# Kernel tuning notes

Measured on AMD Instinct MI355X. Metric: run time of the kernel, lower is better.

## Reference

```python
"""One layer of a bidirectional hybrid encoder (parallel head groups, Hymba-style) applied to two request groups with the same weights.

Inputs:  x_prompt (BATCH, SEQ, D_MODEL), x_sample (DEC_BATCH, DEC_SEQ, D_MODEL), per-layer weights stacked on a leading DEPTH axis.
Outputs: (y_prompt (BATCH, SEQ, D_MODEL), y_sample (DEC_BATCH, DEC_SEQ, D_MODEL)).

Layer: x += W_out [ mLSTM_heads(n) ; GQA_heads(n) ],  n = RMSNorm(x), with one combined input projection
       x += W_down( silu(g) * a ),  [a; g] = DWConv3_centred(W_up RMSNorm(x))
Final RMSNorm.
"""
import jax, jax.numpy as jnp
from jax import lax
import numpy as np

D_MODEL = 1024
BATCH = 1
SEQ = 16384
DEPTH = 1
DEC_BATCH = 16
DEC_SEQ = 2048

HEAD_DIM = 64
M_HEADS = 8
M_WIDTH = M_HEADS * HEAD_DIM
A_HEADS = 8
A_KV_HEADS = 2
A_WIDTH = A_HEADS * HEAD_DIM
KV_WIDTH = A_KV_HEADS * HEAD_DIM
MIX_WIDTH = M_WIDTH + A_WIDTH
N_GATES = 4 * M_HEADS
IN_COLS = 4 * M_WIDTH + N_GATES + A_WIDTH + 2 * KV_WIDTH
D_FF = 2816
CONV_W = 3
GRID_W = 64
CHUNK = 64
Q_BLOCK = 128
ROPE_THETA = 10000.0
EPS = 1e-6


def rmsnorm(x, w):
    xf = x.astype(jnp.float32)
    y = xf * lax.rsqrt(jnp.mean(xf * xf, axis=-1, keepdims=True) + EPS)
    return (y * w.astype(jnp.float32)).astype(x.dtype)


def mlstm_scan(q, k, v, ig, fg):
    """Chunkwise-parallel stabilised mLSTM, one direction.
    q,k,v: (B,H,T,d) float32; ig, fg: (B,H,T) gate pre-activations. Returns (B,H,T,d)."""
    B, H, T, d = q.shape
    nc = T // CHUNK
    logf = jax.nn.log_sigmoid(fg)

    def to_chunks(a):
        a = a.reshape((B, H, nc, CHUNK) + a.shape[3:])
        return jnp.moveaxis(a, 2, 0)

    qc, kc, vc, ic, fc = (to_chunks(a) for a in (q, k, v, ig, logf))
    causal = jnp.tril(jnp.ones((CHUNK, CHUNK), dtype=bool))

    def step(carry, inp):
        C, n, m = carry
        qb, kb, vb, ib, fb = inp
        b = jnp.cumsum(fb, axis=-1)
        Dm = b[..., :, None] - b[..., None, :] + ib[..., None, :]
        Dm = jnp.where(causal, Dm, -jnp.inf)
        inter = b + m[..., None]
        m_t = jnp.maximum(inter, jnp.max(Dm, axis=-1))
        Dw = jnp.exp(Dm - m_t[..., None])
        iw = jnp.exp(inter - m_t)
        s = jnp.einsum('bhld,bhsd->bhls', qb, kb) * Dw
        num = iw[..., None] * jnp.einsum('bhld,bhde->bhle', qb, C) + jnp.einsum('bhls,bhse->bhle', s, vb)
        den = iw * jnp.einsum('bhld,bhd->bhl', qb, n) + jnp.sum(s, axis=-1)
        h = num / jnp.maximum(jnp.abs(den), jnp.exp(-m_t))[..., None]
        bL = b[..., -1]
        wend = bL[..., None] - b + ib
        m_new = jnp.maximum(bL + m, jnp.max(wend, axis=-1))
        dec = jnp.exp(bL + m - m_new)
        we = jnp.exp(wend - m_new[..., None])
        C_new = dec[..., None, None] * C + jnp.einsum('bhs,bhsd,bhse->bhde', we, kb, vb)
        n_new = dec[..., None] * n + jnp.einsum('bhs,bhsd->bhd', we, kb)
        return (C_new, n_new, m_new), h

    init = (jnp.zeros((B, H, d, d), jnp.float32), jnp.zeros((B, H, d), jnp.float32),
            jnp.zeros((B, H), jnp.float32))
    _, hs = lax.scan(step, init, (qc, kc, vc, ic, fc))
    return jnp.moveaxis(hs, 0, 2).reshape(B, H, T, d)


def mlstm_mixer(mq, mk, mv, mo, gates, b_gates, mh_norm_w):
    """Bidirectional mLSTM head group. mq,mk,mv,mo: (B,T,M_WIDTH); gates: (B,T,N_GATES)."""
    B, T, _ = mq.shape

    def heads(a):
        return a.reshape(B, T, M_HEADS, HEAD_DIM).transpose(0, 2, 1, 3).astype(jnp.float32)

    q = heads(mq)
    k = heads(mk) * (HEAD_DIM ** -0.5)
    v = heads(mv)
    g = (gates.astype(jnp.float32) + b_gates.astype(jnp.float32)).transpose(0, 2, 1)
    i_f, i_b, f_f, f_b = jnp.split(g, 4, axis=1)
    h_f = mlstm_scan(q, k, v, i_f, f_f)
    fl = lambda a: jnp.flip(a, axis=2)
    h_b = fl(mlstm_scan(fl(q), fl(k), fl(v), fl(i_b), fl(f_b)))
    h = h_f + h_b
    h = h * lax.rsqrt(jnp.mean(h * h, axis=-1, keepdims=True) + EPS)
    h = h * mh_norm_w.astype(jnp.float32).reshape(M_HEADS, 1, HEAD_DIM)
    h = h.transpose(0, 2, 1, 3).reshape(B, T, M_WIDTH)
    return (jax.nn.sigmoid(mo.astype(jnp.float32)) * h).astype(mq.dtype)


def axial_rope_tables(T):
    """cos/sin tables (T, HEAD_DIM): first half of dims rotate by row index, second half by column index."""
    rows = T // GRID_W
    row = jnp.repeat(jnp.arange(rows, dtype=jnp.float32), GRID_W)
    col = jnp.tile(jnp.arange(GRID_W, dtype=jnp.float32), rows)
    nf = HEAD_DIM // 4
    inv = ROPE_THETA ** (-jnp.arange(nf, dtype=jnp.float32) / nf)
    ar = row[:, None] * inv
    ac = col[:, None] * inv
    ang = jnp.concatenate([ar, ar, ac, ac], axis=-1)
    return jnp.cos(ang), jnp.sin(ang)


def apply_rope(x, cos, sin):
    x1r, x2r, x1c, x2c = jnp.split(x, 4, axis=-1)
    rot = jnp.concatenate([-x2r, x1r, -x2c, x1c], axis=-1)
    return (x.astype(jnp.float32) * cos + rot.astype(jnp.float32) * sin).astype(x.dtype)


def attention_mixer(aq, ak, av, q_norm_w, k_norm_w):
    """Bidirectional GQA with per-head RMS-normed q/k and 2-D axial rotary, swept in 128-query blocks."""
    B, T, _ = aq.shape
    G = A_HEADS // A_KV_HEADS
    q = rmsnorm(aq.reshape(B, T, A_KV_HEADS, G, HEAD_DIM), q_norm_w)
    k = rmsnorm(ak.reshape(B, T, A_KV_HEADS, HEAD_DIM), k_norm_w)
    v = av.reshape(B, T, A_KV_HEADS, HEAD_DIM)
    cos, sin = axial_rope_tables(T)
    q = apply_rope(q, cos[None, :, None, None], sin[None, :, None, None])
    k = apply_rope(k, cos[None, :, None], sin[None, :, None])
    nb = T // Q_BLOCK
    qb = q.reshape(B, nb, Q_BLOCK, A_KV_HEADS, G, HEAD_DIM).transpose(1, 0, 2, 3, 4, 5)
    scale = HEAD_DIM ** -0.5

    def block(qi):
        s = jnp.einsum('bqhgd,bkhd->bhgqk', qi, k).astype(jnp.float32) * scale
        p = jax.nn.softmax(s, axis=-1)
        return jnp.einsum('bhgqk,bkhd->bqhgd', p.astype(v.dtype), v)

    o = lax.map(block, qb)
    return o.transpose(1, 0, 2, 3, 4, 5).reshape(B, T, A_WIDTH)


def centred_dwconv(u, w, b):
    """Depthwise width-3 centred convolution over positions, zero padded. u: (B,T,C), w: (3,C)."""
    up = jnp.pad(u, ((0, 0), (1, 1), (0, 0)))
    return up[:, :-2] * w[0] + up[:, 1:-1] * w[1] + up[:, 2:] * w[2] + b


def encoder_layer(x, w_in, b_gates, mh_norm_w, q_norm_w, k_norm_w, w_out, norm1_w, norm2_w,
                  w_up, conv_w, conv_b, w_down):
    h = rmsnorm(x, norm1_w)
    p = h @ w_in
    cuts = np.cumsum([M_WIDTH, M_WIDTH, M_WIDTH, M_WIDTH, N_GATES, A_WIDTH, KV_WIDTH]).tolist()
    mq, mk, mv, mo, gates, aq, ak, av = jnp.split(p, cuts, axis=-1)
    m_out = mlstm_mixer(mq, mk, mv, mo, gates, b_gates, mh_norm_w)
    a_out = attention_mixer(aq, ak, av, q_norm_w, k_norm_w)
    x = x + jnp.concatenate([m_out, a_out], axis=-1) @ w_out
    h = rmsnorm(x, norm2_w)
    u = centred_dwconv(h @ w_up, conv_w, conv_b)
    a, g = jnp.split(u, 2, axis=-1)
    return x + (jax.nn.silu(g) * a) @ w_down


def run_trunk(x, w_in, b_gates, mh_norm_w, q_norm_w, k_norm_w, w_out, norm1_w, norm2_w,
              w_up, conv_w, conv_b, w_down, final_norm_w):
    for l in range(DEPTH):
        x = encoder_layer(x, w_in[l], b_gates[l], mh_norm_w[l], q_norm_w[l], k_norm_w[l], w_out[l],
                          norm1_w[l], norm2_w[l], w_up[l], conv_w[l], conv_b[l], w_down[l])
    return rmsnorm(x, final_norm_w)


def setup_inputs(seed: int = 0) -> dict:
    key = jax.random.key(seed)
    ks = jax.random.split(key, 20)
    nrm = jax.random.normal
    f32 = jnp.float32
    forget_bias = jnp.tile(jnp.linspace(3.0, 6.0, M_HEADS, dtype=f32), 2)
    b_gates = jnp.concatenate([
        0.1 * nrm(ks[0], (DEPTH, 2 * M_HEADS), f32),
        forget_bias[None] + 0.1 * nrm(ks[1], (DEPTH, 2 * M_HEADS), f32),
    ], axis=-1)
    conv_center = jnp.array([0.0, 1.0, 0.0], f32).reshape(1, 3, 1)
    return {
        "x_prompt": nrm(ks[2], (BATCH, SEQ, D_MODEL), f32),
        "x_sample": nrm(ks[3], (DEC_BATCH, DEC_SEQ, D_MODEL), f32),
        "w_in": nrm(ks[4], (DEPTH, D_MODEL, IN_COLS), f32) * D_MODEL ** -0.5,
        "b_gates": b_gates,
        "mh_norm_w": 1.0 + 0.05 * nrm(ks[5], (DEPTH, M_WIDTH), f32),
        "q_norm_w": 1.0 + 0.05 * nrm(ks[6], (DEPTH, HEAD_DIM), f32),
        "k_norm_w": 1.0 + 0.05 * nrm(ks[7], (DEPTH, HEAD_DIM), f32),
        "w_out": nrm(ks[8], (DEPTH, MIX_WIDTH, D_MODEL), f32) * MIX_WIDTH ** -0.5,
        "norm1_w": 1.0 + 0.05 * nrm(ks[9], (DEPTH, D_MODEL), f32),
        "norm2_w": 1.0 + 0.05 * nrm(ks[10], (DEPTH, D_MODEL), f32),
        "w_up": nrm(ks[11], (DEPTH, D_MODEL, 2 * D_FF), f32) * D_MODEL ** -0.5,
        "conv_w": conv_center + 0.3 * nrm(ks[12], (DEPTH, CONV_W, 2 * D_FF), f32),
        "conv_b": 0.01 * nrm(ks[13], (DEPTH, 2 * D_FF), f32),
        "w_down": nrm(ks[14], (DEPTH, D_FF, D_MODEL), f32) * D_FF ** -0.5,
        "final_norm_w": 1.0 + 0.05 * nrm(ks[15], (D_MODEL,), f32),
    }


def reference(x_prompt, x_sample, w_in, b_gates, mh_norm_w, q_norm_w, k_norm_w, w_out, norm1_w, norm2_w,
              w_up, conv_w, conv_b, w_down, final_norm_w):
    y_prompt = run_trunk(x_prompt, w_in, b_gates, mh_norm_w, q_norm_w, k_norm_w, w_out, norm1_w, norm2_w,
                         w_up, conv_w, conv_b, w_down, final_norm_w)
    y_sample = run_trunk(x_sample, w_in, b_gates, mh_norm_w, q_norm_w, k_norm_w, w_out, norm1_w, norm2_w,
                         w_up, conv_w, conv_b, w_down, final_norm_w)
    return (y_prompt, y_sample)
```

## Files before the change

### kernel.hip

```cpp
#define MK_FUSED 1
#include <hip/hip_runtime.h>
#include <hip/hip_bf16.h>
#include <cstdio>
#include <cstdint>
#include <cmath>
namespace pg8 {
#define PG8_LAS __attribute__((address_space(3)))
typedef unsigned short bf16_t;
typedef short bf16x8 __attribute__((ext_vector_type(8)));
typedef float f32x4 __attribute__((ext_vector_type(4)));
typedef unsigned u32x4 __attribute__((ext_vector_type(4)));
constexpr int BM = 256, BK = 64, HALF = 128, HTB = HALF * BK * 2  , STAGE_BYTES = 8 * HTB, NXCD = 8, WGM = 8;

__host__ __device__ __forceinline__ int lds_byte(int r, int c) { const int st = (r >> 4) * 2 + (c >> 5), rr = r & 15, cc = c & 31, ob = rr * 64 + cc * 2; return st * 1024 + (ob ^ (((ob >> 9) & 1) << 5)); }
__host__ __device__ __forceinline__ void stage_rc(int b, int& R, int& C) { const int st = b / 1024, sb = b % 1024, swz = sb ^ (((sb >> 9) & 1) << 5); R = (st >> 1) * 16 + swz / 64; C = (st & 1) * 32 + (swz % 64) / 2; }
__host__ __device__ __forceinline__ int perm32(int rho) { const int n = rho >> 4, i = rho & 15; return 8 * (i >> 2) + 4 * n + (i & 3); }

struct Unit { int pm, pn; };
struct Gemm { const bf16_t* A; const bf16_t* Bt; int M, N, K; };

struct StaticOrder {
    int nM, nN, nwg, G, c;
    __host__ __device__ void init(int M, int N, int G_, int c_) { nM = M / BM; nN = N / BM; nwg = nM * nN; G = G_; c = c_; }
    __host__ __device__ bool next(int i, Unit& u) const {
        const long L = (long)i * G + c; if (L >= nwg) return false;
        int wgid = (int)L; { const int q = nwg / NXCD, r = nwg % NXCD, xcd = wgid % NXCD, off = wgid / NXCD; wgid = (xcd < r ? xcd * (q + 1) : r * (q + 1) + (xcd - r) * q) + off; }
        const int nig = WGM * nN, gid = wgid / nig, fm = gid * WGM, gsz = (nM - fm) < WGM ? (nM - fm) : WGM;
        u.pm = fm + ((wgid % nig) % gsz); u.pn = (wgid % nig) / gsz; return true;
    }
    __device__ __forceinline__ void a_ready(const Unit&) const {}
    __device__ __forceinline__ void done(const Unit&) const {}
};

__device__ __forceinline__ unsigned cvt_pk_bf16(float lo, float hi) { unsigned r; asm volatile("v_cvt_pk_bf16_f32 %0, %1, %2" : "=v"(r) : "v"(lo), "v"(hi)); return r; }
typedef float f32x2 __attribute__((ext_vector_type(2)));
constexpr int T0_ROWS = 16384;
struct EpiIn {
    static constexpr bool PERM = true, AFTER_DRAIN = false;
    bf16_t *MIX, *MK, *MV, *MO, *KV; float* G; const float* bg;
    __device__ __forceinline__ void operator()(const f32x4 (&acc)[2][2][4][2], const Unit& u, int wr, int wc, int fr, int fq) const {
        const int row0 = u.pm * BM + wr * 64 + fr; const int pn = u.pn;
        if (pn == 11) {
            if (wc == 0) {
                const f32x4 b0 = *(const f32x4*)(bg + 8 * fq), b1 = *(const f32x4*)(bg + 8 * fq + 4);
#pragma unroll
                for (int ai = 0; ai < 2; ++ai)
#pragma unroll
                    for (int m = 0; m < 4; ++m) { float* gp = G + (size_t)(row0 + ai * HALF + m * 16) * 32 + 8 * fq;
                        *(f32x4*)gp = acc[ai][0][m][0] + b0; *(f32x4*)(gp + 4) = acc[ai][0][m][1] + b1; }
            }
            return;
        }
        bf16_t* base; int ldc; float sc = 1.f;
        if (pn < 2) { base = MIX + pn * 256; ldc = 1024; }
        else if (pn < 4) { base = MK + (pn - 2) * 256; ldc = 512; sc = 0.125f; }
        else if (pn < 6) { base = MV + (pn - 4) * 256; ldc = 512; }
        else if (pn < 8) { base = MO + (pn - 6) * 256; ldc = 512; }
        else if (pn < 10) { base = MIX + 512 + (pn - 8) * 256; ldc = 1024; }
        else { base = KV; ldc = 256; }
        const int col0 = wc * 32 + 8 * fq;
#pragma unroll
        for (int ai = 0; ai < 2; ++ai)
#pragma unroll
            for (int m = 0; m < 4; ++m) { bf16_t* rowp = base + (size_t)(row0 + ai * HALF + m * 16) * ldc + col0;
#pragma unroll
                for (int bj = 0; bj < 2; ++bj) { const f32x4 v0 = acc[ai][bj][m][0] * sc, v1 = acc[ai][bj][m][1] * sc;
                    u32x4 w; w.x = cvt_pk_bf16(v0[0], v0[1]); w.y = cvt_pk_bf16(v0[2], v0[3]); w.z = cvt_pk_bf16(v1[0], v1[1]); w.w = cvt_pk_bf16(v1[2], v1[3]);
                    *(u32x4*)(rowp + bj * HALF) = w; } }
    }
};
template <bool WRITE_B> struct EpiRes {
    static constexpr bool PERM = false, AFTER_DRAIN = false;
    const float* base0; const float* base1; float* out; bf16_t* xb; float* part; int row_off;
    __device__ __forceinline__ void operator()(const f32x4 (&acc)[2][2][4][2], const Unit& u, int wr, int wc, int fr, int fq) const {
        typedef unsigned u32x2v __attribute__((ext_vector_type(2)));
#pragma unroll
        for (int ai = 0; ai < 2; ++ai)
#pragma unroll
            for (int m = 0; m < 4; ++m) {
                const int r = row_off + u.pm * BM + ai * HALF + wr * 64 + m * 16 + fr;
                const float* brow = (r < T0_ROWS) ? base0 + (size_t)r * 1024 : base1 + (size_t)(r - T0_ROWS) * 1024;
                float ss = 0.f;
#pragma unroll
                for (int bj = 0; bj < 2; ++bj)
#pragma unroll
                    for (int n = 0; n < 2; ++n) { const int col = u.pn * BM + bj * HALF + wc * 32 + n * 16 + 4 * fq;
                        const f32x4 o = *(const f32x4*)(brow + col) + acc[ai][bj][m][n];
                        *(f32x4*)(out + (size_t)r * 1024 + col) = o; ss += (o[0] * o[0] + o[1] * o[1]) + (o[2] * o[2] + o[3] * o[3]);
                        if (WRITE_B) { u32x2v w; w.x = cvt_pk_bf16(o[0], o[1]); w.y = cvt_pk_bf16(o[2], o[3]); *(u32x2v*)(xb + (size_t)r * 1024 + col) = w; } }
                ss += __shfl_xor(ss, 16); ss += __shfl_xor(ss, 32);
                if (fq == 0) part[(size_t)r * 16 + u.pn * 4 + wc] = ss;
            }
    }
};
struct EpiUp {
    static constexpr bool PERM = true, AFTER_DRAIN = false;
    bf16_t* U; const float* part; int row_off; int ldu;
    __device__ __forceinline__ void operator()(const f32x4 (&acc)[2][2][4][2], const Unit& u, int wr, int wc, int fr, int fq) const {
        const int col0 = u.pn * BM + wc * 32 + 8 * fq;
#pragma unroll
        for (int ai = 0; ai < 2; ++ai)
#pragma unroll
            for (int m = 0; m < 4; ++m) { const int rl = u.pm * BM + ai * HALF + wr * 64 + m * 16 + fr;
                const f32x4* pp = (const f32x4*)(part + (size_t)(row_off + rl) * 16); const f32x4 a = pp[0], b = pp[1], c = pp[2], d = pp[3];
                const float ss = ((a[0] + a[1]) + (a[2] + a[3])) + ((b[0] + b[1]) + (b[2] + b[3])) + ((c[0] + c[1]) + (c[2] + c[3])) + ((d[0] + d[1]) + (d[2] + d[3]));
                const float rinv = 1.0f / sqrtf(ss * (1.0f / 1024.0f) + 1e-6f);
                bf16_t* rowp = U + (size_t)rl * ldu + col0;
#pragma unroll
                for (int bj = 0; bj < 2; ++bj) { const f32x4 v0 = acc[ai][bj][m][0] * rinv, v1 = acc[ai][bj][m][1] * rinv;
                    u32x4 w; w.x = cvt_pk_bf16(v0[0], v0[1]); w.y = cvt_pk_bf16(v0[2], v0[3]); w.z = cvt_pk_bf16(v1[0], v1[1]); w.w = cvt_pk_bf16(v1[2], v1[3]);
                    *(u32x4*)(rowp + bj * HALF) = w; } }
    }
};

template <class Epi, class Sched, bool ALIGN_EPI = false, bool SP2 = false>
__device__ __forceinline__ void gemm_phase(PG8_LAS unsigned char* lds, const Gemm g, const Sched& S, const Epi& E) {
    const int tid = threadIdx.x, wid = __builtin_amdgcn_readfirstlane(tid >> 6), lane = tid & 63, wr = wid >> 2, wc = wid & 3, fr = lane & 15, fq = lane >> 4;
    const int K = g.K, nt = K / BK;
    unsigned voffA[2], voffB[2];
#pragma unroll
    for (int i = 0; i < 2; ++i) { int R, C; stage_rc(tid * 16 + i * 8192, R, C); const int Rb = Epi::PERM ? ((R & ~31) + perm32(R & 31)) : R;
        voffA[i] = (unsigned)(R * K + C) * 2u; voffB[i] = (unsigned)(Rb * K + C) * 2u; }
    const size_t kstep = (size_t)(BK * 2);
    const size_t hstep = (size_t)HALF * K * 2;
    const size_t tstep = 2 * hstep;
    const unsigned ldsw = (unsigned)wid * 1024u;
    const int aoff = lds_byte(wr * 64 + fr, fq * 8), boff = lds_byte(wc * 32 + fr, fq * 8);
#define PG8_SA(b, h) (((b) * 2 + (h)) * HTB)
#define PG8_SB(b, h) ((4 + (b) * 2 + (h)) * HTB)
#define PG8_STAGE(bufoff, gbase, voff) do { _Pragma("unroll") for (int _i = 0; _i < 2; ++_i) \
        __builtin_amdgcn_global_load_lds((const unsigned*)((const char*)(gbase) + (voff)[_i]), (PG8_LAS unsigned*)(lds + (bufoff) + ldsw + _i * 8192), 16, 0, 0); } while (0)
#define PG8_LDA(dst, b, h) do { _Pragma("unroll") for (int m = 0; m < 4; ++m) _Pragma("unroll") for (int k = 0; k < 2; ++k) dst[m][k] = *(const PG8_LAS bf16x8*)(lds + PG8_SA(b, h) + aoff + m * 2048 + k * 1024); } while (0)
#define PG8_LDB(dst, b, h) do { _Pragma("unroll") for (int n = 0; n < 2; ++n) _Pragma("unroll") for (int k = 0; k < 2; ++k) dst[n][k] = *(const PG8_LAS bf16x8*)(lds + PG8_SB(b, h) + boff + n * 2048 + k * 1024); } while (0)
#define PG8_MMA(ai, bj, At, Bt) do { __builtin_amdgcn_s_setprio(1); _Pragma("unroll") for (int m = 0; m < 4; ++m) _Pragma("unroll") for (int n = 0; n < 2; ++n) _Pragma("unroll") for (int k = 0; k < 2; ++k) \
        acc[ai][bj][m][n] = __builtin_amdgcn_mfma_f32_16x16x32_bf16(Bt[n][k], At[m][k], acc[ai][bj][m][n], 0, 0, 0); __builtin_amdgcn_s_setprio(0); } while (0)
#define PG8_WAIT_V(n) asm volatile("s_waitcnt vmcnt(" #n ")" ::: "memory")
#define PG8_WAIT_L(n) asm volatile("s_waitcnt lgkmcnt(" #n ")" ::: "memory")
#define PG8_BAR __builtin_amdgcn_s_barrier()
#define PG8_SCHED __builtin_amdgcn_sched_barrier(0)
    Unit cur, nxt; int ui = 0;
    if (!S.next(0, cur)) return;
    f32x4 acc[2][2][4][2];
#pragma unroll
    for (int a = 0; a < 2; ++a)
#pragma unroll
        for (int b = 0; b < 2; ++b)
#pragma unroll
            for (int m = 0; m < 4; ++m)
#pragma unroll
                for (int n = 0; n < 2; ++n) acc[a][b][m][n] = (f32x4){0.f, 0.f, 0.f, 0.f};
    bf16x8 At[4][2], B0[2][2], B1[2][2];
    const char* cA = (const char*)g.A + (size_t)cur.pm * tstep; const char* cB = (const char*)g.Bt + (size_t)cur.pn * tstep;
    S.a_ready(cur);
    if constexpr (SP2) {
        PG8_STAGE(PG8_SB(0, 0), cB, voffB); PG8_STAGE(PG8_SB(0, 1), cB + hstep, voffB); PG8_STAGE(PG8_SA(0, 0), cA, voffA); PG8_STAGE(PG8_SA(0, 1), cA + hstep, voffA);
        if (wr == 1) PG8_BAR;
        PG8_WAIT_V(2); PG8_BAR;
        PG8_STAGE(PG8_SB(1, 0), cB + kstep, voffB); PG8_STAGE(PG8_SA(1, 0), cA + kstep, voffA); PG8_STAGE(PG8_SB(1, 1), cB + hstep + kstep, voffB);
        PG8_WAIT_V(6); PG8_BAR;
    } else {
        PG8_STAGE(PG8_SB(0, 0), cB, voffB); PG8_STAGE(PG8_SA(0, 0), cA, voffA); PG8_STAGE(PG8_SB(0, 1), cB + hstep, voffB); PG8_STAGE(PG8_SA(0, 1), cA + hstep, voffA);
        if (wr == 1) PG8_BAR;
        PG8_WAIT_V(4); PG8_BAR;
        PG8_STAGE(PG8_SB(1, 0), cB + kstep, voffB); PG8_STAGE(PG8_SA(1, 0), cA + kstep, voffA); PG8_STAGE(PG8_SB(1, 1), cB + hstep + kstep, voffB);
        PG8_WAIT_V(6); PG8_BAR;
    }
    for (;;) {
        const bool has_next = S.next(ui + 1, nxt);
        const char* nA = has_next ? (const char*)g.A + (size_t)nxt.pm * tstep : cA; const char* nB = has_next ? (const char*)g.Bt + (size_t)nxt.pn * tstep : cB;
        for (int t = 0; t < nt; t += 2) {
            const bool last = (t == nt - 2);
            const char* a1 = cA + (size_t)(t + 1) * kstep;
            const char* a2 = last ? nA : cA + (size_t)(t + 2) * kstep; const char* b2 = last ? nB : cB + (size_t)(t + 2) * kstep;
            const char* a3 = a2 + kstep; const char* b3 = b2 + kstep;
            if (last && has_next) S.a_ready(nxt);
            if constexpr (SP2) {
            PG8_LDB(B0, 0, 0); PG8_LDB(B1, 0, 1); PG8_SCHED; PG8_LDA(At, 0, 0); PG8_STAGE(PG8_SA(1, 1), a1 + hstep, voffA);
            PG8_WAIT_V(8); PG8_WAIT_L(0); PG8_BAR; PG8_MMA(0, 0, At, B0); PG8_MMA(0, 1, At, B1); PG8_BAR; PG8_SCHED;
            PG8_LDA(At, 0, 1); PG8_STAGE(PG8_SB(0, 0), b2, voffB); PG8_STAGE(PG8_SB(0, 1), b2 + hstep, voffB); PG8_STAGE(PG8_SA(0, 0), a2, voffA);
            PG8_WAIT_V(8); PG8_WAIT_L(0); PG8_BAR; PG8_MMA(1, 0, At, B0); PG8_MMA(1, 1, At, B1); PG8_BAR; PG8_SCHED;
            PG8_LDB(B0, 1, 0); PG8_LDB(B1, 1, 1); PG8_SCHED; PG8_LDA(At, 1, 0); PG8_STAGE(PG8_SA(0, 1), a2 + hstep, voffA);
            PG8_WAIT_V(8); PG8_WAIT_L(0); PG8_BAR; PG8_MMA(0, 0, At, B0); PG8_MMA(0, 1, At, B1); PG8_BAR; PG8_SCHED;
            PG8_LDA(At, 1, 1); PG8_STAGE(PG8_SB(1, 0), b3, voffB); PG8_STAGE(PG8_SB(1, 1), b3 + hstep, voffB); PG8_STAGE(PG8_SA(1, 0), a3, voffA);
            PG8_WAIT_V(8); PG8_WAIT_L(0); PG8_BAR; PG8_MMA(1, 0, At, B0); PG8_MMA(1, 1, At, B1); PG8_BAR; PG8_SCHED;
            } else {
            PG8_LDB(B0, 0, 0); PG8_SCHED; PG8_LDA(At, 0, 0); PG8_STAGE(PG8_SA(1, 1), a1 + hstep, voffA);
            PG8_WAIT_L(8); PG8_BAR; PG8_WAIT_L(0); PG8_MMA(0, 0, At, B0); PG8_BAR; PG8_SCHED;
            PG8_LDB(B1, 0, 1); PG8_STAGE(PG8_SB(0, 0), b2, voffB);
            PG8_BAR; PG8_WAIT_L(0); PG8_MMA(0, 1, At, B1); PG8_BAR;
            PG8_LDA(At, 0, 1); PG8_STAGE(PG8_SA(0, 0), a2, voffA);
            PG8_BAR; PG8_WAIT_L(0); PG8_MMA(1, 0, At, B0); PG8_BAR; PG8_SCHED;
            PG8_STAGE(PG8_SB(0, 1), b2 + hstep, voffB);
            PG8_WAIT_V(6); PG8_BAR; PG8_MMA(1, 1, At, B1); PG8_BAR;
            PG8_LDB(B0, 1, 0); PG8_SCHED; PG8_LDA(At, 1, 0); PG8_STAGE(PG8_SA(0, 1), a2 + hstep, voffA);
            PG8_WAIT_L(8); PG8_BAR; PG8_WAIT_L(0); PG8_MMA(0, 0, At, B0); PG8_BAR; PG8_SCHED;
            PG8_LDB(B1, 1, 1); PG8_STAGE(PG8_SB(1, 0), b3, voffB);
            PG8_BAR; PG8_WAIT_L(0); PG8_MMA(0, 1, At, B1); PG8_BAR;
            PG8_LDA(At, 1, 1); PG8_STAGE(PG8_SA(1, 0), a3, voffA);
            PG8_BAR; PG8_WAIT_L(0); PG8_MMA(1, 0, At, B0); PG8_BAR; PG8_SCHED;
            PG8_STAGE(PG8_SB(1, 1), b3 + hstep, voffB);
            PG8_WAIT_V(6); PG8_BAR; PG8_MMA(1, 1, At, B1); PG8_BAR;
            }
        }
        if constexpr (ALIGN_EPI) { if (wr == 0) PG8_BAR; }
        if constexpr (!Epi::AFTER_DRAIN) { E(acc, cur, wr, wc, fr, fq); S.done(cur); }
        if (!has_next) break;
#pragma unroll
        for (int a = 0; a < 2; ++a)
#pragma unroll
            for (int b = 0; b < 2; ++b)
#pragma unroll
                for (int m = 0; m < 4; ++m)
#pragma unroll
                    for (int n = 0; n < 2; ++n) acc[a][b][m][n] = (f32x4){0.f, 0.f, 0.f, 0.f};
        cur = nxt; cA = nA; cB = nB; ++ui;
        if constexpr (ALIGN_EPI) { if (wr == 1) PG8_BAR; }
    }
    PG8_WAIT_V(0);
    if constexpr (!ALIGN_EPI) { if (wr == 0) PG8_BAR; }
    PG8_BAR;
    if constexpr (Epi::AFTER_DRAIN) { E.fused(acc, cur, wr, wc, fr, fq, lds, wid, lane); S.done(cur); }
#undef PG8_SA
#undef PG8_SB
#undef PG8_STAGE
#undef PG8_LDA
#undef PG8_LDB
#undef PG8_MMA
#undef PG8_WAIT_V
#undef PG8_WAIT_L
#undef PG8_BAR
#undef PG8_SCHED
}
}

namespace attn_body {
using bf16=__hip_bfloat16;
using bf16x8=__attribute__((ext_vector_type(8)))short;
using s16x4=__attribute__((ext_vector_type(4)))short;
using f32x16=__attribute__((ext_vector_type(16)))float;
using u32x4=__attribute__((ext_vector_type(4)))unsigned;
constexpr int D=64,QP=1024,KVP=256;
constexpr int NW=8,QBLK=32,QB=QBLK*NW,KVBLK=64;
constexpr int ATTN_UNIT_ROWS=QB;
__device__ __forceinline__ int crow(int r,int hi){return (r&3)+8*(r>>2)+4*hi;}
#define SBAR() __builtin_amdgcn_sched_barrier(0)
__device__ __forceinline__ void cmask(f32x16&p0,f32x16&p1,int jb,int qrel,int hi){
  const float NEG=-INFINITY; int kb=64*jb+4*hi;
  #pragma unroll
  for(int r=0;r<16;++r){int kv=kb+(r&3)+8*(r>>2); if(kv>qrel)p0[r]=NEG; if(kv+32>qrel)p1[r]=NEG;}
}

constexpr int NSLOT=3, SLOTB=8192;
constexpr int LDS_K=0, LDS_V=NSLOT*SLOTB, LDS_WS=2*NSLOT*SLOTB, LDS_OST=LDS_WS+NW*64*4, LDS_BYTES=LDS_OST+NW*4096;
constexpr float C2=0.125f*1.4426950408889634f;
__device__ __forceinline__ void glds16(const void*gsrc,unsigned lds_dst){unsigned keep;
  asm volatile("s_mov_b32 %0, m0\n\ts_mov_b32 m0, %2\n\ts_nop 0\n\tglobal_load_lds_dwordx4 %1, off\n\ts_mov_b32 m0, %0":"=&s"(keep):"v"(gsrc),"s"(lds_dst):"memory");}
__device__ __forceinline__ float max3f(float a,float b,float c){float r;asm("v_max3_f32 %0, %1, %2, %3":"=v"(r):"v"(a),"v"(b),"v"(c));return r;}
__device__ __forceinline__ float max2f(float a,float b){float r;asm("v_max_f32_e32 %0, %1, %2":"=v"(r):"v"(a),"v"(b));return r;}
__device__ __forceinline__ float fadd_s(float a,float b){float r;asm("v_add_f32_e32 %0, %1, %2":"=v"(r):"v"(a),"v"(b));return r;}
__device__ __forceinline__ float fsub_s(float a,float b){float r;asm("v_sub_f32_e32 %0, %1, %2":"=v"(r):"v"(a),"v"(b));return r;}
typedef float f32x2_t __attribute__((ext_vector_type(2))); typedef __bf16 bf16x2_t __attribute__((ext_vector_type(2)));
__device__ __forceinline__ unsigned cvtpk_s(float lo,float hi){f32x2_t v={lo,hi};bf16x2_t b=__builtin_convertvector(v,bf16x2_t);return __builtin_bit_cast(unsigned,b);}
#define WAIT_BAR(N) asm volatile("s_waitcnt vmcnt(" #N ") lgkmcnt(0)\n\ts_barrier":::"memory")

__device__ __forceinline__ void qkt(f32x16&p0,f32x16&p1,const char*Kslot,const bf16x8*qr,const f32x16&negm,int r32,int hi){
  const char*kb=Kslot+hi*1024+r32*16;
  #pragma unroll
  for(int d0=0;d0<4;++d0){
    const bf16x8 b0=*reinterpret_cast<const bf16x8*>(kb+d0*2048);
    const bf16x8 b1=*reinterpret_cast<const bf16x8*>(kb+d0*2048+512);
    if(d0==0){p0=__builtin_amdgcn_mfma_f32_32x32x16_bf16(b0,qr[0],negm,0,0,0);p1=__builtin_amdgcn_mfma_f32_32x32x16_bf16(b1,qr[0],negm,0,0,0);}
    else{p0=__builtin_amdgcn_mfma_f32_32x32x16_bf16(b0,qr[d0],p0,0,0,0);p1=__builtin_amdgcn_mfma_f32_32x32x16_bf16(b1,qr[d0],p1,0,0,0);}}
}
typedef __attribute__((address_space(3))) const char* lds_cptr;
typedef short v4i16_t __attribute__((ext_vector_type(4)));
__device__ __forceinline__ void kload8(bf16x8*kf,lds_cptr kp){
  kf[0]=*(const __attribute__((address_space(3))) bf16x8*)(kp);      kf[1]=*(const __attribute__((address_space(3))) bf16x8*)(kp+512);
  kf[2]=*(const __attribute__((address_space(3))) bf16x8*)(kp+2048); kf[3]=*(const __attribute__((address_space(3))) bf16x8*)(kp+2560);
  kf[4]=*(const __attribute__((address_space(3))) bf16x8*)(kp+4096); kf[5]=*(const __attribute__((address_space(3))) bf16x8*)(kp+4608);
  kf[6]=*(const __attribute__((address_space(3))) bf16x8*)(kp+6144); kf[7]=*(const __attribute__((address_space(3))) bf16x8*)(kp+6656);
}
__device__ __forceinline__ void kload2(bf16x8*kf,lds_cptr kp,int j){ kf[2*j]=*(const __attribute__((address_space(3))) bf16x8*)(kp+j*2048); kf[2*j+1]=*(const __attribute__((address_space(3))) bf16x8*)(kp+j*2048+512); }
__device__ __forceinline__ s16x4 vtr(lds_cptr p){ return __builtin_bit_cast(s16x4,__builtin_amdgcn_ds_read_tr16_b64_v4i16((__attribute__((address_space(3))) v4i16_t*)p)); }
__device__ __forceinline__ float rowmax(const f32x16&p0,const f32x16&p1){
  float a=max3f(p0[0],p0[1],p1[0]),b=max3f(p0[2],p0[3],p1[1]);a=max3f(a,p1[2],p1[3]);
  #pragma unroll
  for(int r=4;r<16;r+=4){a=max3f(a,p0[r],p0[r+1]);b=max3f(b,p0[r+2],p0[r+3]);a=max3f(a,p1[r],p1[r+1]);b=max3f(b,p1[r+2],p1[r+3]);}
  const float m=max2f(a,b);
  auto rr=__builtin_amdgcn_permlane32_swap(__float_as_uint(m),__float_as_uint(m),false,false);
  return max2f(__uint_as_float(rr[0]),__uint_as_float(rr[1]));
}
__device__ __forceinline__ void pv(f32x16*o,int vb,bf16x8 pa0,bf16x8 pa1,bf16x8 pa2,bf16x8 pa3){
  #pragma unroll
  for(int d0=0;d0<2;++d0){s16x4 lo[4],hi[4];
    #pragma unroll
    for(int ks=0;ks<4;++ks){
      asm volatile("ds_read_b64_tr_b16 %0,%1 offset:%c2":"=&v"(lo[ks]):"v"(vb),"i"(d0*4096+ks*1024):"memory");
      asm volatile("ds_read_b64_tr_b16 %0,%1 offset:%c2":"=&v"(hi[ks]):"v"(vb),"i"(d0*4096+ks*1024+512):"memory");}
    asm volatile("s_waitcnt lgkmcnt(0)":::"memory");SBAR();
    #define PK(k) (bf16x8){lo[k][0],lo[k][1],lo[k][2],lo[k][3],hi[k][0],hi[k][1],hi[k][2],hi[k][3]}
    o[d0]=__builtin_amdgcn_mfma_f32_32x32x16_bf16(pa0,PK(0),o[d0],0,0,0);
    o[d0]=__builtin_amdgcn_mfma_f32_32x32x16_bf16(pa1,PK(1),o[d0],0,0,0);
    o[d0]=__builtin_amdgcn_mfma_f32_32x32x16_bf16(pa2,PK(2),o[d0],0,0,0);
    o[d0]=__builtin_amdgcn_mfma_f32_32x32x16_bf16(pa3,PK(3),o[d0],0,0,0);
    #undef PK
  }
}

#ifndef ATTN_STORE16
#define ATTN_STORE16(p,v) (*(u32x4*)(p)=(v))
#endif
template<int THRL> __device__ __forceinline__ void attn_unit(long rowbase,int NT,int qcol,int kcol,int vcol,int qb,const bf16*Q,const bf16*__restrict__ K,const bf16*__restrict__ V,bf16*O,char*shm){
  const int tid=threadIdx.x,lane=tid&63,r32=lane&31,hi=lane>>5; const int wid=__builtin_amdgcn_readfirstlane(tid>>6);
  const int q0=qb*QB;
  const bf16*Qw=Q+(rowbase+q0+wid*QBLK)*QP+qcol;
  const bf16*Kh=K+rowbase*KVP+kcol,*Vh=V+rowbase*KVP+vcol;
  const unsigned lds0=(unsigned)(uintptr_t)shm;
  float*wsf=(float*)(shm+LDS_WS)+wid*64;
  const bf16*ksrc=Kh+(long)lane*KVP+wid*8;
  const bf16*vsrc=Vh+(long)(16*(wid&3)+(lane>>2))*KVP+(wid>>2)*32+(lane&3)*8;
  const unsigned kdst=lds0+LDS_K+wid*1024, vdst=lds0+LDS_V+wid*1024;
  #define DMA_K(t,slot) glds16(ksrc+(long)(t)*KVBLK*KVP,(unsigned)__builtin_amdgcn_readfirstlane(kdst+(slot)))
  #define DMA_V(t,slot) glds16(vsrc+(long)(t)*KVBLK*KVP,(unsigned)__builtin_amdgcn_readfirstlane(vdst+(slot)))
  const int vb0=(int)(lds0+LDS_V)+((lane>>4)&1)*32+(lane&3)*8+(4*hi+((lane&15)>>2))*64;
  const char*Kbase=shm+LDS_K; bf16x8 kf[8];
  const lds_cptr shm3=(lds_cptr)shm; const lds_cptr kp0=shm3+LDS_K+hi*1024+r32*16; const lds_cptr vp0=shm3+LDS_V+((lane>>4)&1)*32+(lane&3)*8+(4*hi+((lane&15)>>2))*64;
  DMA_K(0,0);DMA_V(0,0);DMA_K(1,SLOTB);
  bf16x8 qr[4];
  #pragma unroll
  for(int d0=0;d0<4;++d0)qr[d0]=*reinterpret_cast<const bf16x8*>(&Qw[(long)r32*QP+d0*16+hi*8]);
  float mhat=0.f,l_reg=0.f;f32x16 o[2];o[0]=f32x16{};o[1]=f32x16{};f32x16 negm=f32x16{};asm volatile("":"+v"(negm));
  #define CMASK(P0,P1,t) do{}while(0)
  bool resc=false;
  #define START(P0,P1) do{ const float rm=rowmax(P0,P1); resc=false; \
    { const float dl=rm; mhat=fadd_s(mhat,dl); \
      _Pragma("unroll") for(int r=0;r<16;++r){P0[r]=fsub_s(P0[r],dl);P1[r]=fsub_s(P1[r],dl);} \
      _Pragma("unroll") for(int r=0;r<16;++r)negm[r]=-mhat; asm volatile("":"+v"(negm)); } \
    _Pragma("unroll") for(int r=0;r<16;++r)P0[r]=__builtin_amdgcn_exp2f(P0[r]); }while(0)
  #define RESC() do{ if(resc){ asm volatile("s_waitcnt lgkmcnt(0)":::"memory"); \
      _Pragma("unroll") for(int d_=0;d_<2;++d_) _Pragma("unroll") for(int r=0;r<16;++r)o[d_][r]*=wsf[crow(r,hi)]; } }while(0)
  f32x16 pA0,pA1,pB0,pB1;
  int sl_prev=0,sl_cur=0,sl_next=SLOTB;
  #define ROT() do{sl_prev=sl_cur;sl_cur=sl_next;sl_next=(sl_next==(NSLOT-1)*SLOTB)?0:sl_next+SLOTB;}while(0)
  DMA_K(2,2*SLOTB);
  WAIT_BAR(3);
  qkt(pA0,pA1,Kbase,qr,negm,r32,hi);asm volatile("s_nop 15\n\ts_nop 7":"+v"(pA0),"+v"(pA1));CMASK(pA0,pA1,0);
  START(pA0,pA1);
  _Pragma("unroll") for(int r=0;r<16;++r)pA1[r]=__builtin_amdgcn_exp2f(pA1[r]);
  WAIT_BAR(0);
  DMA_K(3,0);DMA_V(1,SLOTB);
  ROT();
  kload8(kf,kp0+sl_cur);
  WAIT_BAR(2);
  s16x4 vlo[8],vhi[8]; u32x4 pw0,pw1,pw2,pw3;
  #define PKW(P,B) cvtpk_s(P[B],P[B+1])
  #define PAF(k) __builtin_bit_cast(bf16x8,pw##k)
  #define VFR(i) (bf16x8){vlo[i][0],vlo[i][1],vlo[i][2],vlo[i][3],vhi[i][0],vhi[i][1],vhi[i][2],vhi[i][3]}
  #define PIN(x) asm volatile("":"+v"(x))
  #define MX3(a,b,c) __builtin_fmaxf(__builtin_fmaxf((a),(b)),(c))
  #define GAPA(MF,A0,A1,A2,A3,W0,W1,PW) do{ MF; sacc+=A0; sacc+=A1; sacc+=A2; sacc+=A3; PIN(sacc); W0; W1; PIN(PW); SBAR(); }while(0)
  #define EX(v) __builtin_amdgcn_exp2f(v)
  #define GAPB(MF,X,B) do{ MF; X[B]=EX(X[B]); X[B+1]=EX(X[B+1]); X[B+2]=EX(X[B+2]); X[B+3]=EX(X[B+3]); PIN(X); SBAR(); }while(0)
  #define VRD(i) do{ vlo[i]=vtr(vp_+(((i)>>2)*4096+((i)&3)*1024)); vhi[i]=vtr(vp_+(((i)>>2)*4096+((i)&3)*1024+512)); }while(0)
  #define KRD(G,j) do{ if(G){ kload2(kf,kp0+sl_next,j); SBAR(); } }while(0)
  #define STEP(C0,C1,P0,P1,t,GK,GV,GL) do{ SBAR(); \
    const lds_cptr vp_=vp0+sl_prev; \
    VRD(0); SBAR(); float sacc=(P0[0]+P0[1]); \
    GAPA(C0=__builtin_amdgcn_mfma_f32_32x32x16_bf16(kf[0],qr[0],negm,0,0,0), P0[2],P0[3],P0[4],P0[5],     pw0[0]=PKW(P0,0), pw0[1]=PKW(P0,2), pw0); \
    VRD(4); SBAR(); GAPA(C1=__builtin_amdgcn_mfma_f32_32x32x16_bf16(kf[1],qr[0],negm,0,0,0), P0[6],P0[7],P0[8],P0[9],     pw0[2]=PKW(P0,4), pw0[3]=PKW(P0,6), pw0); \
    VRD(1); SBAR(); GAPA(C0=__builtin_amdgcn_mfma_f32_32x32x16_bf16(kf[2],qr[1],C0,0,0,0),   P0[10],P0[11],P0[12],P0[13], pw1[0]=PKW(P0,8), pw1[1]=PKW(P0,10), pw1); \
    VRD(5); SBAR(); GAPA(C1=__builtin_amdgcn_mfma_f32_32x32x16_bf16(kf[3],qr[1],C1,0,0,0),   P0[14],P0[15],P1[0],P1[1],   pw1[2]=PKW(P0,12),pw1[3]=PKW(P0,14), pw1); \
    VRD(2); SBAR(); GAPA(C0=__builtin_amdgcn_mfma_f32_32x32x16_bf16(kf[4],qr[2],C0,0,0,0),   P1[2],P1[3],P1[4],P1[5],     pw2[0]=PKW(P1,0), pw2[1]=PKW(P1,2), pw2); \
    VRD(6); SBAR(); GAPA(C1=__builtin_amdgcn_mfma_f32_32x32x16_bf16(kf[5],qr[2],C1,0,0,0),   P1[6],P1[7],P1[8],P1[9],     pw2[2]=PKW(P1,4), pw2[3]=PKW(P1,6), pw2); \
    VRD(3); SBAR(); GAPA(C0=__builtin_amdgcn_mfma_f32_32x32x16_bf16(kf[6],qr[3],C0,0,0,0),   P1[10],P1[11],P1[12],P1[13], pw3[0]=PKW(P1,8), pw3[1]=PKW(P1,10), pw3); \
    VRD(7); SBAR(); GAPA(C1=__builtin_amdgcn_mfma_f32_32x32x16_bf16(kf[7],qr[3],C1,0,0,0),   P1[14],P1[15],0.f,0.f,       pw3[2]=PKW(P1,12),pw3[3]=PKW(P1,14), pw3); \
    l_reg+=sacc; \
    if(GK){DMA_K((t)+3,sl_cur);} if(GV){DMA_V((t)+1,sl_next);} \
    CMASK(C0,C1,t); \
    { float a=MX3(C0[0],C0[1],C1[0]),b=MX3(C0[2],C0[3],C1[1]); a=MX3(a,C1[2],C1[3]); \
      _Pragma("unroll") for(int r=4;r<16;r+=4){a=MX3(a,C0[r],C0[r+1]);b=MX3(b,C0[r+2],C0[r+3]);a=MX3(a,C1[r],C1[r+1]);b=MX3(b,C1[r+2],C1[r+3]);} \
      float rm=__builtin_fmaxf(a,b); { auto rr=__builtin_amdgcn_permlane32_swap(__float_as_uint(rm),__float_as_uint(rm),false,false); rm=__builtin_fmaxf(__uint_as_float(rr[0]),__uint_as_float(rr[1])); } \
      resc=false; \
      if(__builtin_expect(__any(rm>(float)THRL),0)){ const float dl=__builtin_fmaxf(rm,0.f); mhat+=dl; \
        _Pragma("unroll") for(int r=0;r<16;++r){C0[r]-=dl;C1[r]-=dl;} \
        _Pragma("unroll") for(int r=0;r<16;++r)negm[r]=-mhat; asm volatile("":"+v"(negm)); \
        const float f=__builtin_amdgcn_exp2f(-dl); l_reg*=f; if(hi==0)wsf[r32]=f; resc=true; } } \
    SBAR(); \
    GAPB(o[0]=__builtin_amdgcn_mfma_f32_32x32x16_bf16(PAF(0),VFR(0),o[0],0,0,0), C0,0); \
    GAPB(o[1]=__builtin_amdgcn_mfma_f32_32x32x16_bf16(PAF(0),VFR(4),o[1],0,0,0), C0,4); \
    KRD(GL,0); GAPB(o[0]=__builtin_amdgcn_mfma_f32_32x32x16_bf16(PAF(1),VFR(1),o[0],0,0,0), C0,8); \
    KRD(GL,1); GAPB(o[1]=__builtin_amdgcn_mfma_f32_32x32x16_bf16(PAF(1),VFR(5),o[1],0,0,0), C0,12); \
    KRD(GL,2); GAPB(o[0]=__builtin_amdgcn_mfma_f32_32x32x16_bf16(PAF(2),VFR(2),o[0],0,0,0), C1,0); \
    KRD(GL,3); GAPB(o[1]=__builtin_amdgcn_mfma_f32_32x32x16_bf16(PAF(2),VFR(6),o[1],0,0,0), C1,4); \
    GAPB(o[0]=__builtin_amdgcn_mfma_f32_32x32x16_bf16(PAF(3),VFR(3),o[0],0,0,0), C1,8); \
    GAPB(o[1]=__builtin_amdgcn_mfma_f32_32x32x16_bf16(PAF(3),VFR(7),o[1],0,0,0), C1,12); \
    }while(0)
  int t=1;
  #undef CMASK
  #define CMASK(P0,P1,t) do{}while(0)
  for(;t+5<NT;t+=2){
    STEP(pB0,pB1,pA0,pA1,t,true,true,true);     WAIT_BAR(2); RESC(); ROT();
    STEP(pA0,pA1,pB0,pB1,t+1,true,true,true);   WAIT_BAR(2); RESC(); ROT();
  }
  #undef CMASK
  #define CMASK(P0,P1,t) do{}while(0)
  #define ENDW(tt) do{ if((tt)+3<NT){WAIT_BAR(2);} else if((tt)+2<NT){WAIT_BAR(1);} else {WAIT_BAR(0);} }while(0)
  for(;t+1<NT;t+=2){
    STEP(pB0,pB1,pA0,pA1,t,(t+3<NT),(t+1<NT),(t+1<NT));       ENDW(t);   RESC(); ROT();
    STEP(pA0,pA1,pB0,pB1,t+1,(t+4<NT),(t+2<NT),(t+2<NT));     ENDW(t+1); RESC(); ROT();
  }
  STEP(pB0,pB1,pA0,pA1,NT-1,false,false,false); RESC();
  { float sacc=pB0[0]+pB0[1]; _Pragma("unroll") for(int r=2;r<16;++r)sacc+=pB0[r]; _Pragma("unroll") for(int r=0;r<16;++r)sacc+=pB1[r]; l_reg+=sacc;
    pw0=(u32x4){PKW(pB0,0),PKW(pB0,2),PKW(pB0,4),PKW(pB0,6)};pw1=(u32x4){PKW(pB0,8),PKW(pB0,10),PKW(pB0,12),PKW(pB0,14)};pw2=(u32x4){PKW(pB1,0),PKW(pB1,2),PKW(pB1,4),PKW(pB1,6)};pw3=(u32x4){PKW(pB1,8),PKW(pB1,10),PKW(pB1,12),PKW(pB1,14)};
    SBAR(); pv(o,vb0+sl_cur,PAF(0),PAF(1),PAF(2),PAF(3)); }
  #undef PKW
  #undef PAF
  #undef VFR
  #undef PIN
  #undef MX3
  #undef GAPA
  #undef GAPB
  #undef EX
  #undef VRD
  #undef KRD
  #undef STEP
  #undef ENDW
  {auto rr=__builtin_amdgcn_permlane32_swap(__float_as_uint(l_reg),__float_as_uint(l_reg),false,false);l_reg=__uint_as_float(rr[0])+__uint_as_float(rr[1]);}
  if(hi==0)wsf[32+r32]=l_reg;asm volatile("s_waitcnt lgkmcnt(0)":::"memory");
  float rli[16];
  #pragma unroll
  for(int r=0;r<16;++r)rli[r]=__builtin_amdgcn_rcpf(wsf[32+crow(r,hi)]);
  bf16*Ow=O+(rowbase+q0+wid*QBLK)*QP+qcol;
  { bf16*stg=(bf16*)(shm+LDS_OST)+wid*2048;
    #pragma unroll
    for(int r=0;r<16;++r){const int orow=crow(r,hi);
      #pragma unroll
      for(int d0=0;d0<2;++d0)stg[orow*64+d0*32+r32]=__float2bfloat16(o[d0][r]*rli[r]);}
    asm volatile("s_waitcnt lgkmcnt(0)":::"memory");
    #pragma unroll
    for(int i=0;i<4;++i){const int row=i*8+(lane>>3),ch=lane&7; const u32x4 v=*(const u32x4*)(stg+row*64+ch*8); ATTN_STORE16(Ow+(long)row*QP+ch*8,v);} }
  asm volatile("s_waitcnt lgkmcnt(0)\n\ts_barrier":::"memory");
  #undef DMA_K
  #undef DMA_V
  #undef CMASK
  #undef START
  #undef RESC
  #undef ROT
}
constexpr int ATTN_LDS_BYTES=LDS_BYTES;

struct AttnUnit { long rowbase; int NT, h, qb; };
struct UnitOrder {
  int vcu, G;
  __device__ __forceinline__ UnitOrder(int grid,int v):vcu(v),G(grid){}
  __device__ __forceinline__ bool next(int i,AttnUnit&u)const{
    const int v=vcu+(i/6)*G, j=i%6; if(v>=256)return false;
    if(j<2){ const int pu=2*v+j; u.rowbase=0; u.NT=256; u.h=pu>>6; u.qb=pu&63; }
    else { const int su=4*v+(j-2); u.rowbase=16384+(long)(su>>6)*2048; u.NT=32; u.h=(su>>3)&7; u.qb=su&7; }
    return true; }
};
template<int THRL=8> __device__ __forceinline__ void attn_phase(char*lds,const bf16*MIXQ,const bf16*KV,bf16*MIXO,const UnitOrder&S){
  AttnUnit u;
  for(int i=0;S.next(i,u);++i){ attn_unit<THRL>(u.rowbase,u.NT,512+u.h*64,(u.h>>2)*64,128+(u.h>>2)*64,u.qb,MIXQ,KV,KV,MIXO,lds); }
}
namespace mls {
constexpr int SC=256, ST_STRIDE=4176, NITEM=192*8;
constexpr int ML_K=0, ML_V=32768, ML_ARR=65536, ML_CF=73728, ML_CB=82944, ML_N=92160, ML_SCAL=92672, ML_WS=93184, ML_STG=95232, ML_END=128000;
constexpr int CROWB=144;
constexpr float L2E=1.4426950408889634f, MEPS=1e-6f;
typedef float f32x4m __attribute__((ext_vector_type(4)));
__device__ __forceinline__ float blo(unsigned w){return __builtin_bit_cast(float,w<<16);}
__device__ __forceinline__ float bhi(unsigned w){return __builtin_bit_cast(float,w&0xffff0000u);}
__device__ __forceinline__ float sbf(short v){return __builtin_bit_cast(float,((unsigned)(unsigned short)v)<<16);}
__device__ __forceinline__ float logsig(float x){ return x<0.f ? x-log1pf(__expf(x)) : -log1pf(__expf(-x)); }
__device__ __forceinline__ float scan_sum(float v,int lane){
  #pragma unroll
  for(int o=1;o<64;o<<=1){ const float t=__shfl_up(v,o); if(lane>=o) v+=t; } return v; }
__device__ __forceinline__ float scan_max(float v,int lane){
  #pragma unroll
  for(int o=1;o<64;o<<=1){ const float t=__shfl_up(v,o); if(lane>=o) v=fmaxf(v,t); } return v; }
__device__ __forceinline__ float rscan_max(float v,int lane){
  #pragma unroll
  for(int o=1;o<64;o<<=1){ const float t=__shfl_down(v,o); if(lane+o<64) v=fmaxf(v,t); } return v; }
__device__ __forceinline__ float wmaxf(float v){
  #pragma unroll
  for(int o=1;o<64;o<<=1) v=fmaxf(v,__shfl_xor(v,o));
  return v; }
template<int MODE> __device__ __forceinline__ void gate_setup(const float*GT,long row0,int h,const float*st,char*shm,int lane){
  float*ARR=(float*)(shm+ML_ARR); float*SCAL=(float*)(shm+ML_SCAL);
  float i_f[4],i_b[4],lf[4],lb[4];
  #pragma unroll
  for(int k=0;k<4;++k){ const float*g=GT+(row0+4*lane+k)*32; i_f[k]=g[h]; i_b[k]=g[8+h]; lf[k]=logsig(g[16+h]); lb[k]=logsig(g[24+h]); }
  float pf[4],pb[4]; pf[0]=lf[0]; pb[0]=lb[0];
  #pragma unroll
  for(int k=1;k<4;++k){ pf[k]=pf[k-1]+lf[k]; pb[k]=pb[k-1]+lb[k]; }
  const float inF=scan_sum(pf[3],lane), inB=scan_sum(pb[3],lane); const float offF=inF-pf[3], offB=inB-pb[3];
  const float totF=__shfl(inF,63), totB=__shfl(inB,63);
  float P[4],R[4];
  #pragma unroll
  for(int k=0;k<4;++k){ P[k]=offF+pf[k]; R[k]=totB-(offB+pb[k])+lb[k]; }
  if(MODE==1){
    float wF[4],wB[4]; float mxF=-INFINITY,mxB=-INFINITY;
    #pragma unroll
    for(int k=0;k<4;++k){ wF[k]=totF-P[k]+i_f[k]; wB[k]=(totB-R[k])+i_b[k]; mxF=fmaxf(mxF,wF[k]); mxB=fmaxf(mxB,wB[k]); }
    const float aF=wmaxf(mxF), aB=wmaxf(mxB);
    #pragma unroll
    for(int k=0;k<4;++k){ ARR[4*lane+k]=__expf(wF[k]-aF); ARR[256+4*lane+k]=__expf(wB[k]-aB); }
    if(lane==0){ SCAL[0]=aF; SCAL[1]=totF; SCAL[2]=aB; SCAL[3]=totB; }
  } else {
    const float mFp=st[4162], mBp=st[ST_STRIDE+4162];
    float gF[4],gB[4],pm[4],sm[4];
    #pragma unroll
    for(int k=0;k<4;++k){ gF[k]=i_f[k]-P[k]; gB[k]=i_b[k]-R[k]; }
    pm[0]=gF[0]; sm[3]=gB[3];
    #pragma unroll
    for(int k=1;k<4;++k){ pm[k]=fmaxf(pm[k-1],gF[k]); sm[3-k]=fmaxf(sm[4-k],gB[3-k]); }
    const float inc=scan_max(pm[3],lane); float exc=__shfl_up(inc,1); if(lane==0)exc=-INFINITY;
    const float incr=rscan_max(sm[0],lane); float excr=__shfl_down(incr,1); if(lane==63)excr=-INFINITY;
    #pragma unroll
    for(int k=0;k<4;++k){ const int s=4*lane+k; const float muF=fmaxf(mFp,fmaxf(exc,pm[k])), muB=fmaxf(mBp,fmaxf(excr,sm[k]));
      ARR[s]=gF[k]*L2E; ARR[256+s]=gB[k]*L2E; ARR[512+s]=muF*L2E; ARR[768+s]=muB*L2E; ARR[1024+s]=__expf(mFp-muF); ARR[1280+s]=__expf(mBp-muB);
      ARR[1536+s]=__expf(-(P[k]+muF)); ARR[1792+s]=__expf(-(R[k]+muB)); }
  }
}
__device__ __forceinline__ void load_kv(const bf16*Kh,const bf16*Vh,unsigned lds0,int wid,int lane){
  #pragma unroll
  for(int t=0;t<4;++t){
    glds16(Kh+(long)(t*64+lane)*512+wid*8,(unsigned)__builtin_amdgcn_readfirstlane(lds0+ML_K+t*8192+wid*1024));
    glds16(Vh+(long)(t*64+16*(wid&3)+(lane>>2))*512+(wid>>2)*32+(lane&3)*8,(unsigned)__builtin_amdgcn_readfirstlane(lds0+ML_V+t*8192+wid*1024)); }
}
__device__ __forceinline__ void m1_item(int item,const bf16*MK,const bf16*MV,const float*GT,float*STATE,char*shm){
  const int tid=threadIdx.x,lane=tid&63,r32=lane&31,hi=lane>>5; const int wid=__builtin_amdgcn_readfirstlane(tid>>6);
  const int scg=item>>3,h=item&7; const long row0=(long)scg*SC;
  const unsigned lds0=(unsigned)(uintptr_t)shm;
  load_kv(MK+row0*512+h*64,MV+row0*512+h*64,lds0,wid,lane);
  float*st=STATE+(size_t)item*2*ST_STRIDE;
  if(wid==0) gate_setup<1>(GT,row0,h,st,shm,lane);
  asm volatile("s_waitcnt vmcnt(0) lgkmcnt(0)":::"memory"); __syncthreads();
  const float*ARR=(const float*)(shm+ML_ARR);
  const int dir=wid>>2, mt=(wid>>1)&1, nt=wid&1;
  const float*we=ARR+dir*256;
  f32x16 acc=f32x16{};
  const lds_cptr shm3=(lds_cptr)shm;
  const lds_cptr vp0=shm3+ML_V+mt*4096+((lane>>4)&1)*32+(lane&3)*8+(4*hi+((lane&15)>>2))*64;
  const int kcol=32*nt+16*((lane>>4)&1)+4*(lane&3);
  const lds_cptr kp0=shm3+ML_K+(kcol>>3)*1024+(4*hi+((lane&15)>>2))*16+(kcol&7)*2;
  #pragma unroll
  for(int t=0;t<4;++t){
    #pragma unroll
    for(int ks=0;ks<4;++ks){
      const s16x4 alo=vtr(vp0+t*8192+ks*1024), ahi=vtr(vp0+t*8192+ks*1024+512);
      const s16x4 klo=vtr(kp0+t*8192+ks*256), khi=vtr(kp0+t*8192+ks*256+128);
      const f32x4m w0=*(const f32x4m*)(we+64*t+16*ks+4*hi), w1=*(const f32x4m*)(we+64*t+16*ks+8+4*hi);
      u32x4 aw; aw[0]=cvtpk_s(sbf(alo[0])*w0[0],sbf(alo[1])*w0[1]); aw[1]=cvtpk_s(sbf(alo[2])*w0[2],sbf(alo[3])*w0[3]);
      aw[2]=cvtpk_s(sbf(ahi[0])*w1[0],sbf(ahi[1])*w1[1]); aw[3]=cvtpk_s(sbf(ahi[2])*w1[2],sbf(ahi[3])*w1[3]);
      const bf16x8 Bf=(bf16x8){klo[0],klo[1],klo[2],klo[3],khi[0],khi[1],khi[2],khi[3]};
      acc=__builtin_amdgcn_mfma_f32_32x32x16_bf16(__builtin_bit_cast(bf16x8,aw),Bf,acc,0,0,0); } }
  float*cst=st+(size_t)dir*ST_STRIDE;
  #pragma unroll
  for(int r=0;r<16;++r) cst[(32*mt+crow(r,hi))*64+32*nt+r32]=acc[r];
  if(tid<128){ const int d=tid>>6, dk=tid&63; const float*wv=ARR+d*256; float s=0.f;
    const unsigned short*kimg=(const unsigned short*)(shm+ML_K+(dk>>3)*1024+(dk&7)*2);
    for(int t=0;t<4;++t) for(int kl=0;kl<64;++kl) s+=wv[64*t+kl]*__builtin_bit_cast(float,((unsigned)kimg[t*4096+kl*8])<<16);
    st[(size_t)d*ST_STRIDE+4096+dk]=s; }
  if(tid==0){ const float*SCAL=(const float*)(shm+ML_SCAL); st[4160]=SCAL[0]; st[4161]=SCAL[1]; st[ST_STRIDE+4160]=SCAL[2]; st[ST_STRIDE+4161]=SCAL[3]; }
  __syncthreads();
}
__device__ __forceinline__ void m2_scan(float*STATE,int gt,int NTH){
  constexpr int NV=1040, NP=16*NV, NS=16*16*NV;
  for(int ti=gt;ti<NP+NS;ti+=NTH){
    int seq,r; if(ti<NP){seq=0;r=ti;} else { const int r2=ti-NP; seq=1+r2/NP; r=r2%NP; }
    const int hd=r/NV, e=r%NV, h=hd>>1, dir=hd&1;
    const int nsc=seq==0?64:8, sc0=seq==0?0:64+(seq-1)*8;
    f32x4m state=(f32x4m){0.f,0.f,0.f,0.f}; float m=0.f;
    for(int s0=0;s0<nsc;s0+=8){
      f32x4m loc[8]; float av[8],bl[8];
      #pragma unroll
      for(int j=0;j<8;++j){ const int step=s0+j, c=dir?nsc-1-step:step; float*base=STATE+((size_t)((sc0+c)*8+h)*2+dir)*ST_STRIDE;
        loc[j]=*(const f32x4m*)(base+4*e); av[j]=base[4160]; bl[j]=base[4161]; }
      #pragma unroll
      for(int j=0;j<8;++j){ const int step=s0+j, c=dir?nsc-1-step:step; float*base=STATE+((size_t)((sc0+c)*8+h)*2+dir)*ST_STRIDE;
        *(f32x4m*)(base+4*e)=state; if(e==0) base[4162]=m;
        const float mn=fmaxf(bl[j]+m,av[j]), dec=__expf(bl[j]+m-mn), wl=__expf(av[j]-mn);
        state=state*dec+loc[j]*wl; m=mn; }
    }
  }
}
__device__ __forceinline__ void m3_item(int item,const bf16*Q,const bf16*MK,const bf16*MV,const bf16*MO,const float*GT,const float*STATE,const float*mhw,bf16*OUT,char*shm){
  const int tid=threadIdx.x,lane=tid&63,r32=lane&31,hi=lane>>5; const int wid=__builtin_amdgcn_readfirstlane(tid>>6);
  const int scg=item>>3,h=item&7; const long row0=(long)scg*SC;
  const unsigned lds0=(unsigned)(uintptr_t)shm;
  load_kv(MK+row0*512+h*64,MV+row0*512+h*64,lds0,wid,lane);
  const float*st=STATE+(size_t)item*2*ST_STRIDE;
  { const int dv=tid>>3,c8=tid&7;
    #pragma unroll
    for(int d=0;d<2;++d){ const f32x4m a=*(const f32x4m*)(st+(size_t)d*ST_STRIDE+dv*64+c8*8), b=*(const f32x4m*)(st+(size_t)d*ST_STRIDE+dv*64+c8*8+4);
      u32x4 w; w[0]=cvtpk_s(a[0],a[1]); w[1]=cvtpk_s(a[2],a[3]); w[2]=cvtpk_s(b[0],b[1]); w[3]=cvtpk_s(b[2],b[3]);
      *(u32x4*)(shm+(d?ML_CB:ML_CF)+dv*CROWB+c8*16)=w; } }
  if(tid<128) ((float*)(shm+ML_N))[tid]=st[(size_t)(tid>>6)*ST_STRIDE+4096+(tid&63)];
  if(wid==0) gate_setup<3>(GT,row0,h,st,shm,lane);
  asm volatile("s_waitcnt vmcnt(0) lgkmcnt(0)":::"memory"); __syncthreads();
  const float*ARR=(const float*)(shm+ML_ARR);
  const int l=32*wid+r32; const long qrow=row0+l;
  bf16x8 qr[4];
  #pragma unroll
  for(int ks=0;ks<4;++ks) qr[ks]=*reinterpret_cast<const bf16x8*>(&Q[qrow*1024+h*64+ks*16+hi*8]);
  const float muF=ARR[512+l], muB=ARR[768+l], iwF=ARR[1024+l], iwB=ARR[1280+l], flF=ARR[1536+l], flB=ARR[1792+l];
  const float*nF=(const float*)(shm+ML_N); const float*nB=nF+64;
  float qnF=0.f,qnB=0.f;
  f32x16 oF[2],oB[2]; oF[0]=f32x16{}; oF[1]=f32x16{}; oB[0]=f32x16{}; oB[1]=f32x16{};
  #pragma unroll
  for(int ks=0;ks<4;++ks){ float x[8];
    #pragma unroll
    for(int j=0;j<8;++j) x[j]=sbf(qr[ks][j]);
    #pragma unroll
    for(int j=0;j<8;++j){ qnF+=x[j]*nF[16*ks+8*hi+j]; qnB+=x[j]*nB[16*ks+8*hi+j]; }
    { u32x4 wf;
      #pragma unroll
      for(int j=0;j<4;++j) wf[j]=cvtpk_s(x[2*j]*iwF,x[2*j+1]*iwF);
      #pragma unroll
      for(int nt=0;nt<2;++nt){ const bf16x8 bF=*reinterpret_cast<const bf16x8*>(shm+ML_CF+(32*nt+r32)*CROWB+(16*ks+8*hi)*2);
        oF[nt]=__builtin_amdgcn_mfma_f32_32x32x16_bf16(__builtin_bit_cast(bf16x8,wf),bF,oF[nt],0,0,0); } }
    { u32x4 wb;
      #pragma unroll
      for(int j=0;j<4;++j) wb[j]=cvtpk_s(x[2*j]*iwB,x[2*j+1]*iwB);
      #pragma unroll
      for(int nt=0;nt<2;++nt){ const bf16x8 bB=*reinterpret_cast<const bf16x8*>(shm+ML_CB+(32*nt+r32)*CROWB+(16*ks+8*hi)*2);
        oB[nt]=__builtin_amdgcn_mfma_f32_32x32x16_bf16(__builtin_bit_cast(bf16x8,wb),bB,oB[nt],0,0,0); } } }
  qnF+=__shfl_xor(qnF,32); qnB+=__shfl_xor(qnB,32);
  float denF=0.f,denB=0.f;
  const int vb0=(int)(lds0+ML_V)+((lane>>4)&1)*32+(lane&3)*8+(4*hi+((lane&15)>>2))*64;
  const char*Kbase=shm+ML_K;
  const int dt=wid>>1;
  #pragma unroll 1
  for(int kt=0;kt<4;++kt){
    f32x16 p0,p1; const f32x16 z=f32x16{};
    qkt(p0,p1,Kbase+kt*8192,qr,z,r32,hi);
    if(kt<=dt){
      const float*g=ARR+64*kt; u32x4 w0,w1,w2,w3;
      #pragma unroll
      for(int j=0;j<8;++j){ float a0[2],a1[2];
        #pragma unroll
        for(int e=0;e<2;++e){ const int r=2*j+e, k0=crow(r,hi), key0=64*kt+k0;
          a0[e]=p0[r]*__builtin_amdgcn_exp2f(fminf(g[k0]-muF,0.f)); a1[e]=p1[r]*__builtin_amdgcn_exp2f(fminf(g[k0+32]-muF,0.f));
          if(kt==dt){ if(key0>l)a0[e]=0.f; if(key0+32>l)a1[e]=0.f; }
          denF+=a0[e]+a1[e]; }
        const unsigned c0=cvtpk_s(a0[0],a0[1]), c1=cvtpk_s(a1[0],a1[1]);
        if(j<4){ w0[j]=c0; w2[j]=c1; } else { w1[j-4]=c0; w3[j-4]=c1; } }
      pv(oF,vb0+kt*8192,__builtin_bit_cast(bf16x8,w0),__builtin_bit_cast(bf16x8,w1),__builtin_bit_cast(bf16x8,w2),__builtin_bit_cast(bf16x8,w3)); }
    if(kt>=dt){
      const float*g=ARR+256+64*kt; u32x4 w0,w1,w2,w3;
      #pragma unroll
      for(int j=0;j<8;++j){ float a0[2],a1[2];
        #pragma unroll
        for(int e=0;e<2;++e){ const int r=2*j+e, k0=crow(r,hi), key0=64*kt+k0;
          a0[e]=p0[r]*__builtin_amdgcn_exp2f(fminf(g[k0]-muB,0.f)); a1[e]=p1[r]*__builtin_amdgcn_exp2f(fminf(g[k0+32]-muB,0.f));
          if(kt==dt){ if(key0<l)a0[e]=0.f; if(key0+32<l)a1[e]=0.f; }
          denB+=a0[e]+a1[e]; }
        const unsigned c0=cvtpk_s(a0[0],a0[1]), c1=cvtpk_s(a1[0],a1[1]);
        if(j<4){ w0[j]=c0; w2[j]=c1; } else { w1[j-4]=c0; w3[j-4]=c1; } }
      pv(oB,vb0+kt*8192,__builtin_bit_cast(bf16x8,w0),__builtin_bit_cast(bf16x8,w1),__builtin_bit_cast(bf16x8,w2),__builtin_bit_cast(bf16x8,w3)); }
  }
  denF+=__shfl_xor(denF,32); denB+=__shfl_xor(denB,32);
  const float rF=1.f/fmaxf(fabsf(denF+iwF*qnF),flF), rB=1.f/fmaxf(fabsf(denB+iwB*qnB),flB);
  float*wsf=(float*)(shm+ML_WS)+wid*64;
  if(hi==0){ wsf[r32]=rF; wsf[32+r32]=rB; }
  asm volatile("s_waitcnt lgkmcnt(0)":::"memory");
  const float mw0=mhw[h*64+r32], mw1=mhw[h*64+32+r32];
  bf16*stg=(bf16*)(shm+ML_STG)+wid*2048;
  #pragma unroll
  for(int r=0;r<16;++r){ const int orow=crow(r,hi); const float sF=wsf[orow], sB=wsf[32+orow];
    const float h0=oF[0][r]*sF+oB[0][r]*sB, h1=oF[1][r]*sF+oB[1][r]*sB;
    float ss=h0*h0+h1*h1;
    ss+=__shfl_xor(ss,1); ss+=__shfl_xor(ss,2); ss+=__shfl_xor(ss,4); ss+=__shfl_xor(ss,8); ss+=__shfl_xor(ss,16);
    const float rstd=1.f/sqrtf(ss*(1.f/64.f)+MEPS);
    stg[orow*64+r32]=__float2bfloat16(h0*rstd*mw0); stg[orow*64+32+r32]=__float2bfloat16(h1*rstd*mw1); }
  asm volatile("s_waitcnt lgkmcnt(0)":::"memory");
  #pragma unroll
  for(int i=0;i<4;++i){ const int row=i*8+(lane>>3),ch=lane&7; const u32x4 v=*(const u32x4*)(stg+row*64+ch*8);
    const long grow=row0+32*wid+row; const u32x4 mo=*(const u32x4*)(MO+grow*512+h*64+ch*8); u32x4 o;
    #pragma unroll
    for(int j=0;j<4;++j){ const float y0=blo(v[j])/(1.f+__expf(-blo(mo[j]))), y1=bhi(v[j])/(1.f+__expf(-bhi(mo[j]))); o[j]=cvtpk_s(y0,y1); }
    *(u32x4*)(OUT+grow*1024+h*64+ch*8)=o; }
  __syncthreads();
}
}
#undef SBAR
#undef WAIT_BAR
}


constexpr int NWAVES = 8;
constexpr int DM = 1024, T0 = 16384, NSEQ1 = 16, T1 = 2048, M = T0 + NSEQ1 * T1;
constexpr int HD = 64, NH = 8, MW = 512, INC = 2848, INP = 3072, FF = 2816, FF2 = 5632;
constexpr float EPS = 1e-6f;
static_assert(M == 49152 && M % 256 == 0 && pg8::T0_ROWS == T0, "shapes");

constexpr size_t MiB = 1u << 20;
constexpr size_t WS_CTL = 0, CTL_ZERO_BYTES = 1 * MiB;
constexpr size_t WS_WIN = 2 * MiB, WS_WOUT = 8 * MiB, WS_WUP = 10 * MiB, WS_WDN = 21 * MiB;
constexpr size_t WS_ROPE = 27 * MiB;
constexpr size_t WS_PART1 = 28 * MiB, WS_PART2 = 31 * MiB;
constexpr size_t WS_G = 34 * MiB;
constexpr size_t WS_KV = 40 * MiB;
constexpr size_t WS_XN = 64 * MiB;
constexpr size_t WS_MIX = 160 * MiB;
constexpr size_t WS_MK = 256 * MiB, WS_MV = 304 * MiB, WS_MO = 352 * MiB;
constexpr size_t WS_HF = 400 * MiB;
constexpr size_t WS_U = 160 * MiB, WS_ACT = 336 * MiB;
constexpr size_t WS_END = 496 * MiB;
constexpr int CW_BAR = 4096;

constexpr int RING_OFF = 0, RING_BYTES = 131072;
constexpr int LDSCTL_OFF = RING_BYTES, MISC_OFF = LDSCTL_OFF + 320;
constexpr int LDS_BYTES = 147456;

#define GAS __attribute__((address_space(1)))
#define LAS __attribute__((address_space(3)))
typedef unsigned short bf16;
typedef unsigned v4u __attribute__((ext_vector_type(4)));
typedef float f32x4 __attribute__((ext_vector_type(4)));
typedef GAS unsigned gu32;
#define RLX_AGENT __ATOMIC_RELAXED, __HIP_MEMORY_SCOPE_AGENT
#define LDS_WAIT() asm volatile("s_waitcnt lgkmcnt(0)" ::: "memory")
#define VM_WAIT() asm volatile("s_waitcnt vmcnt(0)" ::: "memory")
__device__ __forceinline__ unsigned f2bf(float f) { unsigned u = __builtin_bit_cast(unsigned, f); return (u + 0x7fffu + ((u >> 16) & 1u)) >> 16; }
__device__ __forceinline__ unsigned pk2(float lo, float hi) { return f2bf(lo) | (f2bf(hi) << 16); }
__device__ __forceinline__ float bf2f(unsigned short b) { return __builtin_bit_cast(float, (unsigned)b << 16); }
__device__ __forceinline__ float bflo(unsigned w) { return __builtin_bit_cast(float, w << 16); }
__device__ __forceinline__ float bfhi(unsigned w) { return __builtin_bit_cast(float, w & 0xffff0000u); }
#define XB_TMO      128
#define XB_XCNT(j)  (256  + 64 * (j))
#define XB_XSUB(j)  (1280 + 64 * (j))
#define XB_XGEN(j)  (2304 + 64 * (j))
#define XB_TOP      3328
#define XB_TOPGEN   3392
#define XCD_BAR_WORDS 3456
#define XB_SPIN_CAP (1u << 24)

__device__ __forceinline__ unsigned xb_ld(unsigned* p)              { return __hip_atomic_load(p, __ATOMIC_RELAXED, __HIP_MEMORY_SCOPE_AGENT); }
__device__ __forceinline__ unsigned xb_add(unsigned* p, unsigned v) { return __hip_atomic_fetch_add(p, v, __ATOMIC_RELAXED, __HIP_MEMORY_SCOPE_AGENT); }
__device__ __forceinline__ unsigned xb_xcc_id() { return (unsigned)__builtin_amdgcn_s_getreg((3 << 11) | 20) & 0xFu; }
#define XB_SPIN(cond, bar) do { unsigned _sp = 0; while (cond) { __builtin_amdgcn_s_sleep(1); \
    if ((++_sp & 255u) == 0u) { if (xb_ld(&(bar)[XB_TMO])) break; if (_sp > XB_SPIN_CAP) { atomicAdd(&(bar)[XB_TMO], 1u); break; } } } } while (0)

struct XcdBarrier {
    unsigned* bar; unsigned x;
    volatile LAS unsigned* st;
};

__device__ __forceinline__ XcdBarrier xcd_barrier_post(unsigned* bar, volatile LAS unsigned* st) {
    XcdBarrier b; b.bar = bar; b.x = xb_xcc_id(); b.st = st;
    if (threadIdx.x == 0) (void)xb_add(&bar[XB_XCNT(b.x)], 1u);
    return b;
}
__device__ __forceinline__ void xcd_barrier_complete(unsigned* bar, unsigned x, unsigned& nloc, unsigned& nx) {
    const unsigned G = gridDim.x * gridDim.y * gridDim.z;
    unsigned sum, cnt, mine, sp = 0u;
    for (;;) {
        sum = 0u; cnt = 0u; mine = 0u;
#pragma unroll
        for (unsigned j = 0; j < 16; ++j) { const unsigned c = xb_ld(&bar[XB_XCNT(j)]); sum += c; cnt += (c > 0u) ? 1u : 0u; mine = (j == x) ? c : mine; }
        if (sum == G) break;
        __builtin_amdgcn_s_sleep(1);
        if ((++sp & 255u) == 0u) { if (xb_ld(&bar[XB_TMO])) break; if (sp > XB_SPIN_CAP) { atomicAdd(&bar[XB_TMO], 1u); break; } }
    }
    nloc = mine > 0u ? mine : 1u; nx = cnt > 0u ? cnt : 1u;
}

__device__ __forceinline__ void xcd_barrier(const XcdBarrier& b) {
    asm volatile("s_waitcnt vmcnt(0)" ::: "memory");
    __syncthreads();
    if (threadIdx.x == 0) {
        unsigned* bar = b.bar;
        __builtin_amdgcn_s_waitcnt(0);
        unsigned nloc = b.st[0], nx = b.st[1];
        if (nloc == 0u) { xcd_barrier_complete(bar, b.x, nloc, nx); b.st[0] = nloc; b.st[1] = nx; }
        const unsigned old = xb_add(&bar[XB_XSUB(b.x)], 1u);
        const unsigned gen = old / nloc;
        if (old + 1u == (gen + 1u) * nloc) {
            __builtin_amdgcn_fence(__ATOMIC_RELEASE, "agent");
            asm volatile("s_waitcnt vmcnt(0)" ::: "memory");
            const unsigned og = xb_add(&bar[XB_TOP], 1u);
            const unsigned tg = og / nx;
            if (og + 1u == (tg + 1u) * nx) xb_add(&bar[XB_TOPGEN], 1u);
            else XB_SPIN(xb_ld(&bar[XB_TOPGEN]) == tg, bar);
            __builtin_amdgcn_fence(__ATOMIC_ACQUIRE, "agent");
            xb_add(&bar[XB_XGEN(b.x)], 1u);
            asm volatile("s_waitcnt vmcnt(0)" ::: "memory");
        } else {
            XB_SPIN(xb_ld(&bar[XB_XGEN(b.x)]) == gen, bar);
            __builtin_amdgcn_fence(__ATOMIC_ACQUIRE, "agent");
            asm volatile("s_waitcnt vmcnt(0)" ::: "memory");
        }
    }
    __syncthreads();
}

struct Frame {
    LAS unsigned char* lds;
    volatile LAS unsigned* MISC;
    gu32* ctl;
    int tid, lane, wave, vcu, G;
};
struct Args { const float* in[15]; float* out; unsigned char* ws; int ph_lo, ph_hi, chunk, pad; };
#define P_xp (A.in[0])
#define P_xs (A.in[1])
#define P_w_in (A.in[2])
#define P_b_gates (A.in[3])
#define P_mh_norm_w (A.in[4])
#define P_q_norm_w (A.in[5])
#define P_k_norm_w (A.in[6])
#define P_w_out (A.in[7])
#define P_norm1_w (A.in[8])
#define P_norm2_w (A.in[9])
#define P_w_up (A.in[10])
#define P_conv_w (A.in[11])
#define P_conv_b (A.in[12])
#define P_w_down (A.in[13])
#define P_final_norm_w (A.in[14])
#define P_out (A.out)
#define P_WIN ((bf16*)(A.ws + WS_WIN))
#define P_WOUT ((bf16*)(A.ws + WS_WOUT))
#define P_WUP ((bf16*)(A.ws + WS_WUP))
#define P_WDN ((bf16*)(A.ws + WS_WDN))
#define P_KV ((bf16*)(A.ws + WS_KV))
#define P_XN ((bf16*)(A.ws + WS_XN))
#define P_MIX ((bf16*)(A.ws + WS_MIX))
#define P_MK ((bf16*)(A.ws + WS_MK))
#define P_MV ((bf16*)(A.ws + WS_MV))
#define P_MO ((bf16*)(A.ws + WS_MO))
#define P_U ((bf16*)(A.ws + WS_U))
#define P_ACT ((bf16*)(A.ws + WS_ACT))
#define P_ROPE ((float*)(A.ws + WS_ROPE))
#define P_PART1 ((float*)(A.ws + WS_PART1))
#define P_PART2 ((float*)(A.ws + WS_PART2))
#define P_GT ((float*)(A.ws + WS_G))
#define P_HF ((float*)(A.ws + WS_HF))
__device__ __constant__ float ROPE_INV[16] = {1.0f, 0.5623413251903491f, 0.31622776601683794f, 0.1778279410038923f, 0.1f, 0.05623413251903491f, 0.03162277660168379f, 0.01778279410038923f,
                                              0.01f, 0.005623413251903491f, 0.003162277660168379f, 0.001778279410038923f, 0.001f, 0.0005623413251903491f, 0.00031622776601683794f, 0.0001778279410038923f};
constexpr float C2Q = 0.125f * 1.4426950408889634f;

__device__ __forceinline__ float wave_sum(float v) {
#pragma unroll
    for (int o = 1; o < 64; o <<= 1) v += __shfl_xor(v, o);
    return v;
}
__device__ __forceinline__ void transpose_item(const float* src, int sstride, const float* kscale, bf16* dst, int dpitch, int k0, LAS float* scr, int lane) {
#pragma unroll 8
    for (int i = 0; i < 32; ++i) { const int kk = 2 * i + (lane >> 5); float v = src[(size_t)(k0 + kk) * sstride + (lane & 31)]; if (kscale) v *= kscale[k0 + kk]; scr[kk * 33 + (lane & 31)] = v; }
    LDS_WAIT(); asm volatile("" ::: "memory");
    const int c = lane & 7;
#pragma unroll
    for (int j = 0; j < 4; ++j) { const int n = (lane >> 3) + 8 * j; const LAS float* s = scr + (8 * c) * 33 + n;
        v4u o; o.x = pk2(s[0 * 33], s[1 * 33]); o.y = pk2(s[2 * 33], s[3 * 33]); o.z = pk2(s[4 * 33], s[5 * 33]); o.w = pk2(s[6 * 33], s[7 * 33]);
        *(GAS v4u*)(dst + (size_t)n * dpitch + k0 + 8 * c) = o; }
    LDS_WAIT(); asm volatile("" ::: "memory");
}
__device__ __forceinline__ void rope_entry(float* ROPE, int e) {
    const int idx = e >> 4, i = e & 15; const int pos = idx < 256 ? idx : idx - 256;
    const float ang = (float)pos * ROPE_INV[i];
    const double TWO_PI = 6.283185307179586476925;
    const double a = (double)ang, k = rint(a * (1.0 / TWO_PI)), r = a - k * TWO_PI;
    const double x = r * 0.25, x2 = x * x;
    const double s = x * (1.0 + x2 * (-1.0 / 6 + x2 * (1.0 / 120 + x2 * (-1.0 / 5040 + x2 * (1.0 / 362880 + x2 * (-1.0 / 39916800 + x2 * (1.0 / 6227020800.0)))))));
    const double c = 1.0 + x2 * (-0.5 + x2 * (1.0 / 24 + x2 * (-1.0 / 720 + x2 * (1.0 / 40320 + x2 * (-1.0 / 3628800 + x2 * (1.0 / 479001600.0 + x2 * (-1.0 / 87178291200.0)))))));
    const double s2 = 2 * s * c, c2 = 1 - 2 * s * s, s4 = 2 * s2 * c2, c4 = 1 - 2 * s2 * s2;
    ROPE[2 * e] = (float)c4; ROPE[2 * e + 1] = (float)s4;
}
__device__ __forceinline__ void rms_row_to_bf16(const float* xrow, const float* w, bf16* orow, int lane) {
    const GAS f32x4* xr = (const GAS f32x4*)xrow + lane; const GAS f32x4* wr = (const GAS f32x4*)w + lane;
    f32x4 v[4]; float s = 0.f;
#pragma unroll
    for (int j = 0; j < 4; ++j) { v[j] = xr[64 * j]; s += (v[j].x * v[j].x + v[j].y * v[j].y) + (v[j].z * v[j].z + v[j].w * v[j].w); }
    const float rinv = 1.f / sqrtf(wave_sum(s) * (1.f / DM) + EPS);
    GAS unsigned long long* o8 = (GAS unsigned long long*)orow + lane;
#pragma unroll
    for (int j = 0; j < 4; ++j) { const f32x4 ww = wr[64 * j];
        o8[64 * j] = (unsigned long long)pk2(v[j].x * rinv * ww.x, v[j].y * rinv * ww.y) | ((unsigned long long)pk2(v[j].z * rinv * ww.z, v[j].w * rinv * ww.w) << 32); }
}
__device__ __forceinline__ void p0_prologue(Frame& F, const Args& A) {
    LAS float* scr = (LAS float*)(F.lds + RING_OFF + F.wave * 16384);
    const int gw = F.vcu * NWAVES + F.wave, NGW = F.G * NWAVES;
    constexpr int I_IN = 16 * 89, I_OUT = 16 * 32, I_UP = 16 * 176, I_DN = 44 * 32, NITEMS = I_IN + I_OUT + I_UP + I_DN;
    for (int it = gw; it < NITEMS; it += NGW) {
        int r = it;
        if (r < I_IN) { const int kb = r / 89, d0 = 32 * (r % 89);
            const int sc = d0 < 2048 ? d0 : d0 < 2560 ? 2080 + (d0 - 2048) : d0 < 2816 ? 2592 + (d0 - 2560) : 2048 + (d0 - 2816);
            transpose_item(P_w_in + sc, INC, nullptr, P_WIN + (size_t)d0 * DM, DM, 64 * kb, scr, F.lane); continue; } r -= I_IN;
        if (r < I_OUT) { const int kb = r / 32, d0 = 32 * (r % 32); transpose_item(P_w_out + d0, DM, nullptr, P_WOUT + (size_t)d0 * DM, DM, 64 * kb, scr, F.lane); continue; } r -= I_OUT;
        if (r < I_UP) { const int kb = r / 176, nb = r % 176, tile = nb >> 3, wi = nb & 7; const int sc = wi < 4 ? 128 * tile + 32 * wi : FF + 128 * tile + 32 * (wi - 4);
            transpose_item(P_w_up + sc, FF2, P_norm2_w, P_WUP + (size_t)(32 * nb) * DM, DM, 64 * kb, scr, F.lane); continue; } r -= I_UP;
        { const int kb = r / 32, d0 = 32 * (r % 32); transpose_item(P_w_down + d0, DM, nullptr, P_WDN + (size_t)d0 * FF, FF, 64 * kb, scr, F.lane); }
    }
    const int gt = gw * 64 + F.lane, NTH = NGW * 64;
    for (int i = gt; i < (INP - INC) * DM / 8; i += NTH) ((GAS v4u*)(P_WIN + (size_t)INC * DM))[i] = (v4u){0u, 0u, 0u, 0u};
    for (int e = gt; e < 320 * 16; e += NTH) rope_entry(P_ROPE, e);
    for (int m = gw; m < M; m += NGW) rms_row_to_bf16(m < T0 ? P_xp + (size_t)m * DM : P_xs + (size_t)(m - T0) * DM, P_norm1_w, P_XN + (size_t)m * DM, F.lane);
}
__device__ __forceinline__ void rope8(v4u& w, const float* nw, const float* cs, const float* sn, bool second, float outscale) {
    float x[8] = {bflo(w.x), bfhi(w.x), bflo(w.y), bfhi(w.y), bflo(w.z), bfhi(w.z), bflo(w.w), bfhi(w.w)};
    float ss = 0.f;
#pragma unroll
    for (int j = 0; j < 8; ++j) ss += x[j] * x[j];
    ss += __shfl_xor(ss, 1); ss += __shfl_xor(ss, 2); ss += __shfl_xor(ss, 4);
    const float rinv = 1.f / sqrtf(ss * (1.f / 64.f) + EPS);
    float o[8];
#pragma unroll
    for (int j = 0; j < 8; ++j) { const float y = x[j] * rinv * nw[j]; const float p = __shfl_xor(y, 2); o[j] = (second ? y * cs[j] + p * sn[j] : y * cs[j] - p * sn[j]) * outscale; }
    w.x = pk2(o[0], o[1]); w.y = pk2(o[2], o[3]); w.z = pk2(o[4], o[5]); w.w = pk2(o[6], o[7]);
}
__device__ __forceinline__ void p2_rope(Frame& F, const Args& A) {
    const int gw = F.vcu * NWAVES + F.wave, NGW = F.G * NWAVES, lane = F.lane;
    const int sub = lane & 7; const bool second = (sub & 2) != 0, colpart = sub >= 4; const int i0 = 8 * (sub & 1);
    float qw[8], kw[8];
#pragma unroll
    for (int j = 0; j < 8; ++j) { qw[j] = P_q_norm_w[8 * sub + j]; kw[j] = P_k_norm_w[8 * sub + j]; }
    for (int m = gw; m < M; m += NGW) {
        const int t = m < T0 ? m : ((m - T0) & (T1 - 1));
        const int tidx = colpart ? 256 + (t & 63) : (t >> 6);
        const GAS f32x4* tab = (const GAS f32x4*)(P_ROPE + (size_t)(tidx * 16 + i0) * 2);
        float cs[8], sn[8];
#pragma unroll
        for (int j = 0; j < 4; ++j) { const f32x4 v = tab[j]; cs[2 * j] = v.x; sn[2 * j] = v.y; cs[2 * j + 1] = v.z; sn[2 * j + 1] = v.w; }
        { GAS v4u* p = (GAS v4u*)(P_MIX + (size_t)m * DM + 512) + lane; v4u w = *p; rope8(w, qw, cs, sn, second, C2Q); *p = w; }
        if (lane < 16) { GAS v4u* p = (GAS v4u*)(P_KV + (size_t)m * 256) + lane; v4u w = *p; rope8(w, kw, cs, sn, second, 1.0f); *p = w; }
    }
}
__device__ __forceinline__ void p3_mlstm_naive(Frame& F, const Args& A) {
    LAS float* red = (LAS float*)(F.lds);
    LAS float* dred = red + 1024;
    const int tid = F.tid, dv = tid & 63, dkg = F.wave;
    for (int item = blockIdx.x; item < 17 * 8; item += F.G) {
        const int seq = item >> 3, h = item & 7;
        const int T = seq == 0 ? T0 : T1; const long rowbase = seq == 0 ? 0 : T0 + (long)(seq - 1) * T1;
        const float mhw = P_mh_norm_w[h * 64 + dv];
        for (int dir = 0; dir < 2; ++dir) {
            float C[8], nn[8]; float m = 0.f;
#pragma unroll
            for (int i = 0; i < 8; ++i) { C[i] = 0.f; nn[i] = 0.f; }
            const int gi = dir * 8 + h, gf = 16 + dir * 8 + h;
            long row = rowbase + (dir ? T - 1 : 0);
            v4u kw = *(const GAS v4u*)(P_MK + row * 512 + h * 64 + dkg * 8), qw = *(const GAS v4u*)(P_MIX + row * DM + h * 64 + dkg * 8);
            unsigned short vv = P_MV[row * 512 + h * 64 + dv]; float ig = P_GT[row * 32 + gi], fg = P_GT[row * 32 + gf];
            for (int step = 0; step < T; ++step) {
                const long rowc = row; const v4u kc = kw, qc = qw; const float vc = bf2f(vv), igc = ig, fgc = fg;
                if (step + 1 < T) { row = rowbase + (dir ? T - 2 - step : step + 1);
                    kw = *(const GAS v4u*)(P_MK + row * 512 + h * 64 + dkg * 8); qw = *(const GAS v4u*)(P_MIX + row * DM + h * 64 + dkg * 8);
                    vv = P_MV[row * 512 + h * 64 + dv]; ig = P_GT[row * 32 + gi]; fg = P_GT[row * 32 + gf]; }
                const float logf = fgc < 0.f ? fgc - log1pf(expf(fgc)) : -log1pf(expf(-fgc));
                const float m_new = fmaxf(logf + m, igc), a = expf(logf + m - m_new), b = expf(igc - m_new); m = m_new;
                const float k[8] = {bflo(kc.x), bfhi(kc.x), bflo(kc.y), bfhi(kc.y), bflo(kc.z), bfhi(kc.z), bflo(kc.w), bfhi(kc.w)};
                const float q[8] = {bflo(qc.x), bfhi(qc.x), bflo(qc.y), bfhi(qc.y), bflo(qc.z), bfhi(qc.z), bflo(qc.w), bfhi(qc.w)};
                float pn = 0.f, pd = 0.f;
#pragma unroll
                for (int i = 0; i < 8; ++i) { const float bk = b * k[i]; C[i] = a * C[i] + bk * vc; nn[i] = a * nn[i] + bk; pn += q[i] * C[i]; pd += q[i] * nn[i]; }
                const int buf = step & 1; red[buf * 512 + dkg * 64 + dv] = pn; if (dv == 0) dred[buf * 8 + dkg] = pd;
                __syncthreads();
                if (tid < 64) {
                    float num = 0.f, den = 0.f;
#pragma unroll
                    for (int g = 0; g < 8; ++g) { num += red[buf * 512 + g * 64 + dv]; den += dred[buf * 8 + g]; }
                    const float hval = num / fmaxf(fabsf(den), expf(-m));
                    if (dir == 0) P_HF[rowc * 512 + h * 64 + dv] = hval;
                    else { const float hs = hval + P_HF[rowc * 512 + h * 64 + dv]; const float ss = wave_sum(hs * hs);
                        const float y = hs / sqrtf(ss * (1.f / 64.f) + EPS) * mhw; const float mo = bf2f(P_MO[rowc * 512 + h * 64 + dv]);
                        P_MIX[rowc * DM + h * 64 + dv] = (bf16)f2bf(y / (1.f + expf(-mo))); }
                }
            }
            __syncthreads();
        }
    }
}
__device__ __forceinline__ void unpack8(const v4u w, float* x) { x[0] = bflo(w.x); x[1] = bfhi(w.x); x[2] = bflo(w.y); x[3] = bfhi(w.y); x[4] = bflo(w.z); x[5] = bfhi(w.z); x[6] = bflo(w.w); x[7] = bfhi(w.w); }
__device__ __forceinline__ void conv_chunk(Frame& F, const Args& A, int c) {
    const int gt = (F.vcu * NWAVES + F.wave) * 64 + F.lane, NTH = F.G * NWAVES * 64;
    const int Tseq = c == 0 ? T0 : T1;
    const v4u Z = (v4u){0u, 0u, 0u, 0u};
    for (int ti = gt; ti < 256 * 352; ti += NTH) {
        const int cg = ti % 352, seg = ti / 352, j0 = 8 * cg, tile = j0 >> 7, jj = j0 & 127;
        const int ca = tile * 256 + jj;
        float wa[3][8], wg[3][8], ba[8], bg[8];
#pragma unroll
        for (int j = 0; j < 8; ++j) {
#pragma unroll
            for (int tp = 0; tp < 3; ++tp) { wa[tp][j] = P_conv_w[tp * FF2 + j0 + j]; wg[tp][j] = P_conv_w[tp * FF2 + FF + j0 + j]; }
            ba[j] = P_conv_b[j0 + j]; bg[j] = P_conv_b[FF + j0 + j]; }
        const int r0 = seg * 64, p0 = r0 & (Tseq - 1);
        const bf16* Ua = P_U + (size_t)r0 * FF2 + ca; const bf16* Ug = Ua + 128;
        v4u pa = Z, pg = Z;
        if (p0 > 0) { pa = *(const GAS v4u*)(Ua - FF2); pg = *(const GAS v4u*)(Ug - FF2); }
        v4u cua = *(const GAS v4u*)Ua, cug = *(const GAS v4u*)Ug;
        for (int i = 0; i < 64; ++i) {
            v4u na = Z, ng = Z;
            if (i < 63 || p0 + 64 < Tseq) { na = *(const GAS v4u*)(Ua + (size_t)(i + 1) * FF2); ng = *(const GAS v4u*)(Ug + (size_t)(i + 1) * FF2); }
            float xp[8], xc[8], xn[8], yp[8], yc[8], yn[8], o[8];
            unpack8(pa, xp); unpack8(cua, xc); unpack8(na, xn); unpack8(pg, yp); unpack8(cug, yc); unpack8(ng, yn);
#pragma unroll
            for (int j = 0; j < 8; ++j) { const float a = wa[0][j] * xp[j] + wa[1][j] * xc[j] + wa[2][j] * xn[j] + ba[j];
                const float g = wg[0][j] * yp[j] + wg[1][j] * yc[j] + wg[2][j] * yn[j] + bg[j]; o[j] = a * g / (1.f + expf(-g)); }
            v4u w; w.x = pk2(o[0], o[1]); w.y = pk2(o[2], o[3]); w.z = pk2(o[4], o[5]); w.w = pk2(o[6], o[7]);
            *(GAS v4u*)(P_ACT + (size_t)(r0 + i) * FF + j0) = w;
            pa = cua; pg = cug; cua = na; cug = ng;
        }
    }
}
__device__ __forceinline__ void p4_attn_naive(Frame& F, const Args& A) {
    LAS bf16* Ks = (LAS bf16*)F.lds; LAS bf16* Vs = Ks + 4096; LAS float* red = (LAS float*)(F.lds + 16384);
    const int tid = F.tid, qi = tid & 63, part = F.wave;
    for (int item = blockIdx.x; item < (M / 64) * 8; item += F.G) {
        const int h = item & 7, rb = item >> 3; const long row0 = (long)rb * 64;
        const long seqbase = row0 < T0 ? 0 : T0 + ((row0 - T0) / T1) * T1; const int NT = row0 < T0 ? T0 / 64 : T1 / 64;
        float q[64], o[64]; float l = 0.f;
        { const GAS v4u* qp = (const GAS v4u*)(P_MIX + (row0 + qi) * DM + 512 + h * 64);
#pragma unroll
          for (int c = 0; c < 8; ++c) { float t[8]; unpack8(qp[c], t);
#pragma unroll
              for (int j = 0; j < 8; ++j) { q[8 * c + j] = t[j]; o[8 * c + j] = 0.f; } } }
        const int kvh = h >> 2;
        for (int kt = 0; kt < NT; ++kt) {
            __syncthreads();
            { const long kr = seqbase + (long)kt * 64 + (tid >> 3); const int ch = tid & 7;
              *(LAS v4u*)(Ks + (tid >> 3) * 64 + ch * 8) = *(const GAS v4u*)(P_KV + kr * 256 + kvh * 64 + ch * 8);
              *(LAS v4u*)(Vs + (tid >> 3) * 64 + ch * 8) = *(const GAS v4u*)(P_KV + kr * 256 + 128 + kvh * 64 + ch * 8); }
            __syncthreads();
            for (int kk = 0; kk < 8; ++kk) { const int key = part * 8 + kk; float s = 0.f;
#pragma unroll
                for (int c = 0; c < 8; ++c) { float t[8]; unpack8(*(const LAS v4u*)(Ks + key * 64 + c * 8), t);
#pragma unroll
                    for (int j = 0; j < 8; ++j) s += q[8 * c + j] * t[j]; }
                const float pw = exp2f(s); l += pw;
#pragma unroll
                for (int c = 0; c < 8; ++c) { float t[8]; unpack8(*(const LAS v4u*)(Vs + key * 64 + c * 8), t);
#pragma unroll
                    for (int j = 0; j < 8; ++j) o[8 * c + j] += pw * t[j]; } }
        }
        for (int pp = 1; pp < 8; ++pp) {
            __syncthreads();
            if (part == pp) {
#pragma unroll
                for (int d = 0; d < 64; ++d) red[qi * 66 + d] = o[d];
                red[qi * 66 + 64] = l; }
            __syncthreads();
            if (part == 0) {
#pragma unroll
                for (int d = 0; d < 64; ++d) o[d] += red[qi * 66 + d];
                l += red[qi * 66 + 64]; }
        }
        if (part == 0) { const float rl = 1.f / l; GAS v4u* op = (GAS v4u*)(P_MIX + (row0 + qi) * DM + 512 + h * 64);
#pragma unroll
            for (int c = 0; c < 8; ++c) { v4u w; w.x = pk2(o[8 * c] * rl, o[8 * c + 1] * rl); w.y = pk2(o[8 * c + 2] * rl, o[8 * c + 3] * rl); w.z = pk2(o[8 * c + 4] * rl, o[8 * c + 5] * rl); w.w = pk2(o[8 * c + 6] * rl, o[8 * c + 7] * rl); op[c] = w; } }
        __syncthreads();
    }
}
__device__ __forceinline__ void final_norm(Frame& F, const Args& A) {
    const int gw = F.vcu * NWAVES + F.wave, NGW = F.G * NWAVES, lane = F.lane;
    for (int m = gw; m < M; m += NGW) {
        const float ss = wave_sum(lane < 16 ? P_PART2[(size_t)m * 16 + lane] : 0.f);
        const float rinv = 1.f / sqrtf(ss * (1.f / DM) + EPS);
        GAS f32x4* row = (GAS f32x4*)(P_out + (size_t)m * DM) + lane; const GAS f32x4* wr = (const GAS f32x4*)P_final_norm_w + lane;
#pragma unroll
        for (int j = 0; j < 4; ++j) { const f32x4 v = row[64 * j], w = wr[64 * j]; row[64 * j] = v * rinv * w; }
    }
}

#ifndef MK_FUSED
#define MK_FUSED 0
#endif
constexpr int NPH = MK_FUSED ? 16 : 10;
__global__ void __launch_bounds__(NWAVES * 64, 2) enc_fwd(Args args) {
    extern __shared__ __attribute__((aligned(16))) unsigned char lds[];
    Frame F;
    F.lds = (LAS unsigned char*)lds;
    F.MISC = (volatile LAS unsigned*)(F.lds + MISC_OFF);
    F.tid = threadIdx.x; F.lane = F.tid & 63; F.wave = __builtin_amdgcn_readfirstlane(F.tid >> 6);
    F.G = gridDim.x; { const int bx = blockIdx.x; F.vcu = (F.G % 8 == 0) ? (bx % 8) * (F.G / 8) + bx / 8 : bx; }
    const Args& A = args;
    F.ctl = (gu32*)(args.ws + WS_CTL);
    for (int u = F.tid; u < (LDS_BYTES - LDSCTL_OFF) / 4; u += NWAVES * 64) ((LAS unsigned*)(F.lds + LDSCTL_OFF))[u] = 0u;
    __syncthreads();
    const int lo = args.ph_lo, hi = args.ph_hi;
    XcdBarrier bar; bar.bar = (unsigned*)(F.ctl + CW_BAR); bar.x = 0; bar.st = nullptr;
    if (hi - lo > 1) bar = xcd_barrier_post((unsigned*)(F.ctl + CW_BAR), F.MISC + 8);
#ifndef PHMASK
#define PHMASK 0xffff
#endif
#define IN(k) (((PHMASK >> (k)) & 1) && lo <= (k) && (k) < hi)
#define SEAM(k) do { if (IN(k) && IN((k) + 1)) xcd_barrier(bar); } while (0)

    if (IN(0)) { p0_prologue(F, A); SEAM(0); }
    if (IN(1)) {
        pg8::Gemm g{P_XN, P_WIN, M, INP, DM}; pg8::StaticOrder S; S.init(M, INP, F.G, (int)blockIdx.x);
        pg8::EpiIn E{P_MIX, P_MK, P_MV, P_MO, P_KV, P_GT, P_b_gates};
        pg8::gemm_phase<pg8::EpiIn, pg8::StaticOrder, true, true>(F.lds + RING_OFF, g, S, E);
        SEAM(1);
    }
#ifndef MLSTM_NAIVE
#define MLSTM_NAIVE 0
#endif
    if (IN(2)) { p2_rope(F, A);
        if (!MLSTM_NAIVE) for (int item = blockIdx.x; item < attn_body::mls::NITEM; item += F.G)
            attn_body::mls::m1_item(item, (const attn_body::bf16*)P_MK, (const attn_body::bf16*)P_MV, P_GT, P_HF, (char*)lds);
        SEAM(2); }
    if (IN(3)) { if (MLSTM_NAIVE) p3_mlstm_naive(F, A); else attn_body::mls::m2_scan(P_HF, (F.vcu * NWAVES + F.wave) * 64 + F.lane, F.G * NWAVES * 64); SEAM(3); }
#ifndef ATTN_NAIVE
#define ATTN_NAIVE 0
#endif
    if (IN(4) && ATTN_NAIVE) { p4_attn_naive(F, A); SEAM(4); }
    if (IN(4) && !ATTN_NAIVE) {
        const attn_body::UnitOrder S((int)F.G, F.vcu);
        attn_body::attn_phase<8>((char*)lds + RING_OFF, (const attn_body::bf16*)P_MIX, (const attn_body::bf16*)P_KV, (attn_body::bf16*)P_MIX, S);
        if (!MLSTM_NAIVE) for (int item = blockIdx.x; item < attn_body::mls::NITEM; item += F.G)
            attn_body::mls::m3_item(item, (const attn_body::bf16*)P_MIX, (const attn_body::bf16*)P_MK, (const attn_body::bf16*)P_MV, (const attn_body::bf16*)P_MO, P_GT, P_HF, P_mh_norm_w, (attn_body::bf16*)P_MIX, (char*)lds);
        SEAM(4);
    }
    if (IN(5)) {
        pg8::Gemm g{P_MIX, P_WOUT, M, DM, DM}; pg8::StaticOrder S; S.init(M, DM, F.G, (int)blockIdx.x);
        pg8::EpiRes<true> E{P_xp, P_xs, P_out, P_XN, P_PART1, 0};
        pg8::gemm_phase<pg8::EpiRes<true>, pg8::StaticOrder, true, true>(F.lds + RING_OFF, g, S, E);
        SEAM(5);
    }
#if MK_FUSED
#define FFN_CHUNK(c, base) do { const int row_off = (c) * 16384; \
        if (IN(base)) { pg8::Gemm g{P_XN + (size_t)row_off * DM, P_WUP, 16384, FF2, DM}; pg8::StaticOrder S; S.init(16384, FF2, F.G, (int)blockIdx.x); \
            pg8::EpiUp E{P_U, P_PART1, row_off, FF2}; pg8::gemm_phase<pg8::EpiUp, pg8::StaticOrder, true, true>(F.lds + RING_OFF, g, S, E); SEAM(base); } \
        if (IN((base) + 1)) { conv_chunk(F, A, (c)); SEAM((base) + 1); } \
        if (IN((base) + 2)) { pg8::Gemm g{P_ACT, P_WDN, 16384, DM, FF}; pg8::StaticOrder S; S.init(16384, DM, F.G, (int)blockIdx.x); \
            pg8::EpiRes<false> E{P_out, P_out + (size_t)T0 * DM, P_out, nullptr, P_PART2, row_off}; pg8::gemm_phase<pg8::EpiRes<false>, pg8::StaticOrder, true, true>(F.lds + RING_OFF, g, S, E); SEAM((base) + 2); } } while (0)
    FFN_CHUNK(0, 6); FFN_CHUNK(1, 9); FFN_CHUNK(2, 12);
    if (IN(15)) final_norm(F, A);
#else
    {
        const int c = A.chunk, row_off = c * 16384;
        if (IN(6)) {
            pg8::Gemm g{P_XN + (size_t)row_off * DM, P_WUP, 16384, FF2, DM}; pg8::StaticOrder S; S.init(16384, FF2, F.G, (int)blockIdx.x);
            pg8::EpiUp E{P_U, P_PART1, row_off, FF2};
            pg8::gemm_phase<pg8::EpiUp, pg8::StaticOrder, true, true>(F.lds + RING_OFF, g, S, E);
        }
        if (IN(7)) { conv_chunk(F, A, c); }
        if (IN(8)) {
            pg8::Gemm g{P_ACT, P_WDN, 16384, DM, FF}; pg8::StaticOrder S; S.init(16384, DM, F.G, (int)blockIdx.x);
            pg8::EpiRes<false> E{P_out, P_out + (size_t)T0 * DM, P_out, nullptr, P_PART2, row_off};
            pg8::gemm_phase<pg8::EpiRes<false>, pg8::StaticOrder, true, true>(F.lds + RING_OFF, g, S, E);
        }
    }
    if (IN(9)) final_norm(F, A);
#endif
#undef IN
#undef SEAM
}

extern "C" void kernel_launch(void* const* d_in, const int* in_sizes, int n_in, void* d_out, int out_size, void* d_ws, size_t ws_size, hipStream_t stream) {
    static int grid = 0;
    if (grid == 0) {
        if (n_in != 15 || in_sizes[0] != T0 * DM || in_sizes[1] != NSEQ1 * T1 * DM || out_size != M * DM || ws_size < WS_END) {
            fprintf(stderr, "kernel_launch: unexpected shapes (n_in %d, in0 %d, out %d, ws %zu); nothing launched\n", n_in, n_in > 0 ? in_sizes[0] : -1, out_size, ws_size); grid = -1; return; }
        int dev = 0, cus = 0, per_cu = 0;
        if (hipGetDevice(&dev) != hipSuccess || hipDeviceGetAttribute(&cus, hipDeviceAttributeMultiprocessorCount, dev) != hipSuccess) { grid = -1; return; }
        if (hipFuncSetAttribute((const void*)enc_fwd, hipFuncAttributeMaxDynamicSharedMemorySize, LDS_BYTES) != hipSuccess) { fprintf(stderr, "kernel_launch: hipFuncSetAttribute failed\n"); grid = -1; return; }
        if (hipOccupancyMaxActiveBlocksPerMultiprocessor(&per_cu, (const void*)enc_fwd, NWAVES * 64, LDS_BYTES) != hipSuccess || per_cu < 1)
            fprintf(stderr, "kernel_launch: note: occupancy query reports %d workgroups per CU\n", per_cu);
        (void)hipGetLastError();
        grid = cus;
    }
    if (grid < 0) return;
    if (hipMemsetAsync((char*)d_ws + WS_CTL, 0, CTL_ZERO_BYTES, stream) != hipSuccess) { fprintf(stderr, "kernel_launch: hipMemsetAsync failed\n"); return; }
    Args a{};
    for (int i = 0; i < 15; ++i) a.in[i] = (const float*)d_in[i];
    a.out = (float*)d_out; a.ws = (unsigned char*)d_ws;
#if MK_FUSED
    a.ph_lo = 0; a.ph_hi = NPH;
    hipLaunchKernelGGL(enc_fwd, dim3(grid), dim3(NWAVES * 64), LDS_BYTES, stream, a);
#else
    for (int ph = 0; ph < 6; ++ph) { a.ph_lo = ph; a.ph_hi = ph + 1; hipLaunchKernelGGL(enc_fwd, dim3(grid), dim3(NWAVES * 64), LDS_BYTES, stream, a); }
    for (int c = 0; c < 3; ++c) for (int ph = 6; ph < 9; ++ph) { a.ph_lo = ph; a.ph_hi = ph + 1; a.chunk = c; hipLaunchKernelGGL(enc_fwd, dim3(grid), dim3(NWAVES * 64), LDS_BYTES, stream, a); }
    a.ph_lo = 9; a.ph_hi = 10; a.chunk = 0; hipLaunchKernelGGL(enc_fwd, dim3(grid), dim3(NWAVES * 64), LDS_BYTES, stream, a);
#endif
    const hipError_t le = hipPeekAtLastError();
    if (le != hipSuccess) fprintf(stderr, "kernel_launch: launch failed: %s\n", hipGetErrorName(le));
}
```

Before: 2.944 ms.

## Fuse depthwise conv and SiLU gating into up-projection GEMM epilogue

The up-projection GEMM epilogue now applies the RMSNorm scale, the centred 3-tap depthwise conv and the SiLU gating directly. It uses a row permutation of A so that each lane holds consecutive rows, and it passes neighbours through DPP shifts and an LDS exchange. Tile-edge rows are written to a halo buffer and completed in a small fixup phase. This removes the bf16 U intermediate and its write and read round trip, and the FFN runs over all rows at once instead of in three 16384-row chunks. The cost is a heavier epilogue with an extra barrier, more register pressure, and a separate fixup pass.

Result: faster. 2.539 ms (-13.8%).

```diff
diff --git a/kernel.hip b/kernel.hip
--- a/kernel.hip
+++ b/kernel.hip
@@ -36,7 +36,7 @@
 typedef float f32x2 __attribute__((ext_vector_type(2)));
 constexpr int T0_ROWS = 16384;
 struct EpiIn {
-    static constexpr bool PERM = true, AFTER_DRAIN = false;
+    static constexpr bool PERM = true, APERM = false, AFTER_DRAIN = false;
     bf16_t *MIX, *MK, *MV, *MO, *KV; float* G; const float* bg;
     __device__ __forceinline__ void operator()(const f32x4 (&acc)[2][2][4][2], const Unit& u, int wr, int wc, int fr, int fq) const {
         const int row0 = u.pm * BM + wr * 64 + fr; const int pn = u.pn;
@@ -70,7 +70,7 @@
     }
 };
 template <bool WRITE_B> struct EpiRes {
-    static constexpr bool PERM = false, AFTER_DRAIN = false;
+    static constexpr bool PERM = false, APERM = false, AFTER_DRAIN = false;
     const float* base0; const float* base1; float* out; bf16_t* xb; float* part; int row_off;
     __device__ __forceinline__ void operator()(const f32x4 (&acc)[2][2][4][2], const Unit& u, int wr, int wc, int fr, int fq) const {
         typedef unsigned u32x2v __attribute__((ext_vector_type(2)));
@@ -94,7 +94,7 @@
     }
 };
 struct EpiUp {
-    static constexpr bool PERM = true, AFTER_DRAIN = false;
+    static constexpr bool PERM = true, APERM = false, AFTER_DRAIN = false;
     bf16_t* U; const float* part; int row_off; int ldu;
     __device__ __forceinline__ void operator()(const f32x4 (&acc)[2][2][4][2], const Unit& u, int wr, int wc, int fr, int fq) const {
         const int col0 = u.pn * BM + wc * 32 + 8 * fq;
@@ -113,6 +113,101 @@
     }
 };
 
+struct EpiUpConv {
+    static constexpr bool PERM = true, APERM = true, AFTER_DRAIN = false;
+    bf16_t* ACT; const float* part; const float* cw; const float* cb; float* HALO; PG8_LAS float* EX;
+    static __device__ __forceinline__ float dpp_shr1(float oldv, float src) { return __builtin_bit_cast(float, __builtin_amdgcn_update_dpp(__builtin_bit_cast(int, oldv), __builtin_bit_cast(int, src), 0x111, 0xf, 0xf, false)); }
+    static __device__ __forceinline__ float dpp_shl1(float oldv, float src) { return __builtin_bit_cast(float, __builtin_amdgcn_update_dpp(__builtin_bit_cast(int, oldv), __builtin_bit_cast(int, src), 0x101, 0xf, 0xf, false)); }
+    __device__ __forceinline__ void operator()(const f32x4 (&acc)[2][2][4][2], const Unit& u, int wr, int wc, int fr, int fq) const {
+        const int FFW = 2816, cbase = wc * 32 + 8 * fq;
+        f32x4 U[2][2][4][2];
+#pragma unroll
+        for (int ai = 0; ai < 2; ++ai) {
+            const int r = u.pm * BM + ai * HALF + wr * 64 + 4 * fr + fq;
+            const f32x4* pp = (const f32x4*)(part + (size_t)r * 16); const f32x4 a = pp[0], b = pp[1], c = pp[2], d = pp[3];
+            const float ss = ((a[0] + a[1]) + (a[2] + a[3])) + ((b[0] + b[1]) + (b[2] + b[3])) + ((c[0] + c[1]) + (c[2] + c[3])) + ((d[0] + d[1]) + (d[2] + d[3]));
+            const float rmine = 1.0f / sqrtf(ss * (1.0f / 1024.0f) + 1e-6f);
+#pragma unroll
+            for (int m = 0; m < 4; ++m) { const float rinv = __shfl(rmine, fr + 16 * m);
+#pragma unroll
+                for (int bj = 0; bj < 2; ++bj)
+#pragma unroll
+                    for (int n = 0; n < 2; ++n) U[ai][bj][m][n] = acc[ai][bj][m][n] * rinv; } }
+        if (fr == 0) {
+#pragma unroll
+            for (int ai = 0; ai < 2; ++ai)
+#pragma unroll
+                for (int bj = 0; bj < 2; ++bj)
+#pragma unroll
+                    for (int n = 0; n < 2; ++n) *(PG8_LAS f32x4*)(EX + ((2 * ai + wr) * 2 + 0) * 256 + bj * 128 + cbase + 4 * n) = U[ai][bj][0][n];
+            if (wr == 0) {
+#pragma unroll
+                for (int e = 0; e < 2; ++e)
+#pragma unroll
+                    for (int bj = 0; bj < 2; ++bj)
+#pragma unroll
+                        for (int n = 0; n < 2; ++n) *(f32x4*)(HALO + (((size_t)u.pm * 4 + e) * 2 + bj) * FFW + 128 * u.pn + cbase + 4 * n) = U[0][bj][e][n]; }
+        }
+        if (fr == 15) {
+#pragma unroll
+            for (int ai = 0; ai < 2; ++ai)
+#pragma unroll
+                for (int bj = 0; bj < 2; ++bj)
+#pragma unroll
+                    for (int n = 0; n < 2; ++n) *(PG8_LAS f32x4*)(EX + ((2 * ai + wr) * 2 + 1) * 256 + bj * 128 + cbase + 4 * n) = U[ai][bj][3][n];
+            if (wr == 1) {
+#pragma unroll
+                for (int e = 0; e < 2; ++e)
+#pragma unroll
+                    for (int bj = 0; bj < 2; ++bj)
+#pragma unroll
+                        for (int n = 0; n < 2; ++n) *(f32x4*)(HALO + (((size_t)u.pm * 4 + 2 + e) * 2 + bj) * FFW + 128 * u.pn + cbase + 4 * n) = U[1][bj][2 + e][n]; }
+        }
+        asm volatile("s_waitcnt lgkmcnt(0)" ::: "memory"); __builtin_amdgcn_s_barrier(); asm volatile("" ::: "memory");
+        typedef unsigned u32x2c __attribute__((ext_vector_type(2)));
+#pragma unroll
+        for (int n = 0; n < 2; ++n) {
+            const int col = 128 * u.pn + cbase + 4 * n;
+            f32x4 w[3][2], bb[2];
+#pragma unroll
+            for (int bj = 0; bj < 2; ++bj) { bb[bj] = *(const f32x4*)(cb + bj * FFW + col);
+#pragma unroll
+                for (int tp = 0; tp < 3; ++tp) w[tp][bj] = *(const f32x4*)(cw + tp * 2 * FFW + bj * FFW + col); }
+#pragma unroll
+            for (int ai = 0; ai < 2; ++ai) {
+                const int blk = 2 * ai + wr;
+                f32x4 ab[2], be[2];
+#pragma unroll
+                for (int bj = 0; bj < 2; ++bj) {
+                    ab[bj] = blk > 0 ? *(const PG8_LAS f32x4*)(EX + ((blk - 1) * 2 + 1) * 256 + bj * 128 + cbase + 4 * n) : (f32x4){0.f, 0.f, 0.f, 0.f};
+                    be[bj] = blk < 3 ? *(const PG8_LAS f32x4*)(EX + ((blk + 1) * 2 + 0) * 256 + bj * 128 + cbase + 4 * n) : (f32x4){0.f, 0.f, 0.f, 0.f}; }
+#pragma unroll
+                for (int m = 0; m < 4; ++m) {
+                    f32x4 cv[2];
+#pragma unroll
+                    for (int bj = 0; bj < 2; ++bj) {
+                        f32x4 prev, next; const f32x4 cur = U[ai][bj][m][n];
+                        if (m > 0) prev = U[ai][bj][m - 1][n];
+                        else {
+#pragma unroll
+                            for (int j = 0; j < 4; ++j) prev[j] = dpp_shr1(ab[bj][j], U[ai][bj][3][n][j]); }
+                        if (m < 3) next = U[ai][bj][m + 1][n];
+                        else {
+#pragma unroll
+                            for (int j = 0; j < 4; ++j) next[j] = dpp_shl1(be[bj][j], U[ai][bj][0][n][j]); }
+                        cv[bj] = w[0][bj] * prev + w[1][bj] * cur + w[2][bj] * next + bb[bj]; }
+                    float o[4];
+#pragma unroll
+                    for (int j = 0; j < 4; ++j) o[j] = cv[0][j] * cv[1][j] * __builtin_amdgcn_rcpf(1.0f + __expf(-cv[1][j]));
+                    const int tr = ai * HALF + wr * 64 + 4 * fr + m;
+                    if (tr != 0 && tr != 255) { u32x2c wv; wv.x = cvt_pk_bf16(o[0], o[1]); wv.y = cvt_pk_bf16(o[2], o[3]);
+                        *(u32x2c*)(ACT + (size_t)(u.pm * BM + tr) * FFW + col) = wv; }
+                }
+            }
+        }
+    }
+};
+
 template <class Epi, class Sched, bool ALIGN_EPI = false, bool SP2 = false>
 __device__ __forceinline__ void gemm_phase(PG8_LAS unsigned char* lds, const Gemm g, const Sched& S, const Epi& E) {
     const int tid = threadIdx.x, wid = __builtin_amdgcn_readfirstlane(tid >> 6), lane = tid & 63, wr = wid >> 2, wc = wid & 3, fr = lane & 15, fq = lane >> 4;
@@ -120,7 +215,8 @@
     unsigned voffA[2], voffB[2];
 #pragma unroll
     for (int i = 0; i < 2; ++i) { int R, C; stage_rc(tid * 16 + i * 8192, R, C); const int Rb = Epi::PERM ? ((R & ~31) + perm32(R & 31)) : R;
-        voffA[i] = (unsigned)(R * K + C) * 2u; voffB[i] = (unsigned)(Rb * K + C) * 2u; }
+        const int Ra = Epi::APERM ? ((R & ~63) + 4 * (R & 15) + ((R >> 4) & 3)) : R;
+        voffA[i] = (unsigned)(Ra * K + C) * 2u; voffB[i] = (unsigned)(Rb * K + C) * 2u; }
     const size_t kstep = (size_t)(BK * 2);
     const size_t hstep = (size_t)HALF * K * 2;
     const size_t tstep = 2 * hstep;
@@ -677,10 +773,11 @@
     stg[orow*64+r32]=__float2bfloat16(h0*rstd*mw0); stg[orow*64+32+r32]=__float2bfloat16(h1*rstd*mw1); }
   asm volatile("s_waitcnt lgkmcnt(0)":::"memory");
   #pragma unroll
-  for(int i=0;i<4;++i){ const int row=i*8+(lane>>3),ch=lane&7; const u32x4 v=*(const u32x4*)(stg+row*64+ch*8);
+  for(int i=0;i<4;++i){ int row=i*8+(lane>>3); const int ch=lane&7; asm volatile("":"+v"(row));
+    const u32x4 v=*(const u32x4*)(stg+row*64+ch*8);
     const long grow=row0+32*wid+row; const u32x4 mo=*(const u32x4*)(MO+grow*512+h*64+ch*8); u32x4 o;
     #pragma unroll
-    for(int j=0;j<4;++j){ const float y0=blo(v[j])/(1.f+__expf(-blo(mo[j]))), y1=bhi(v[j])/(1.f+__expf(-bhi(mo[j]))); o[j]=cvtpk_s(y0,y1); }
+    for(int j=0;j<4;++j){ const float y0=blo(v[j])*__builtin_amdgcn_rcpf(1.f+__expf(-blo(mo[j]))), y1=bhi(v[j])*__builtin_amdgcn_rcpf(1.f+__expf(-bhi(mo[j]))); o[j]=cvtpk_s(y0,y1); }
     *(u32x4*)(OUT+grow*1024+h*64+ch*8)=o; }
   __syncthreads();
 }
@@ -707,13 +804,15 @@
 constexpr size_t WS_MIX = 160 * MiB;
 constexpr size_t WS_MK = 256 * MiB, WS_MV = 304 * MiB, WS_MO = 352 * MiB;
 constexpr size_t WS_HF = 400 * MiB;
-constexpr size_t WS_U = 160 * MiB, WS_ACT = 336 * MiB;
+constexpr size_t WS_ACT = 160 * MiB, WS_HALO = 430 * MiB;
 constexpr size_t WS_END = 496 * MiB;
 constexpr int CW_BAR = 4096;
 
 constexpr int RING_OFF = 0, RING_BYTES = 131072;
 constexpr int LDSCTL_OFF = RING_BYTES, MISC_OFF = LDSCTL_OFF + 320;
+constexpr int EX_OFF = RING_BYTES + 1024;
 constexpr int LDS_BYTES = 147456;
+static_assert(EX_OFF + 8192 <= LDS_BYTES, "LDS map");
 
 #define GAS __attribute__((address_space(1)))
 #define LAS __attribute__((address_space(3)))
@@ -801,7 +900,7 @@
     LAS unsigned char* lds;
     volatile LAS unsigned* MISC;
     gu32* ctl;
-    int tid, lane, wave, vcu, G;
+    int wave, vcu, G;
 };
 struct Args { const float* in[15]; float* out; unsigned char* ws; int ph_lo, ph_hi, chunk, pad; };
 #define P_xp (A.in[0])
@@ -830,7 +929,7 @@
 #define P_MK ((bf16*)(A.ws + WS_MK))
 #define P_MV ((bf16*)(A.ws + WS_MV))
 #define P_MO ((bf16*)(A.ws + WS_MO))
-#define P_U ((bf16*)(A.ws + WS_U))
+#define P_HALO ((float*)(A.ws + WS_HALO))
 #define P_ACT ((bf16*)(A.ws + WS_ACT))
 #define P_ROPE ((float*)(A.ws + WS_ROPE))
 #define P_PART1 ((float*)(A.ws + WS_PART1))
@@ -887,16 +986,16 @@
         int r = it;
         if (r < I_IN) { const int kb = r / 89, d0 = 32 * (r % 89);
             const int sc = d0 < 2048 ? d0 : d0 < 2560 ? 2080 + (d0 - 2048) : d0 < 2816 ? 2592 + (d0 - 2560) : 2048 + (d0 - 2816);
-            transpose_item(P_w_in + sc, INC, nullptr, P_WIN + (size_t)d0 * DM, DM, 64 * kb, scr, F.lane); continue; } r -= I_IN;
-        if (r < I_OUT) { const int kb = r / 32, d0 = 32 * (r % 32); transpose_item(P_w_out + d0, DM, nullptr, P_WOUT + (size_t)d0 * DM, DM, 64 * kb, scr, F.lane); continue; } r -= I_OUT;
+            transpose_item(P_w_in + sc, INC, nullptr, P_WIN + (size_t)d0 * DM, DM, 64 * kb, scr, ((int)threadIdx.x & 63)); continue; } r -= I_IN;
+        if (r < I_OUT) { const int kb = r / 32, d0 = 32 * (r % 32); transpose_item(P_w_out + d0, DM, nullptr, P_WOUT + (size_t)d0 * DM, DM, 64 * kb, scr, ((int)threadIdx.x & 63)); continue; } r -= I_OUT;
         if (r < I_UP) { const int kb = r / 176, nb = r % 176, tile = nb >> 3, wi = nb & 7; const int sc = wi < 4 ? 128 * tile + 32 * wi : FF + 128 * tile + 32 * (wi - 4);
-            transpose_item(P_w_up + sc, FF2, P_norm2_w, P_WUP + (size_t)(32 * nb) * DM, DM, 64 * kb, scr, F.lane); continue; } r -= I_UP;
-        { const int kb = r / 32, d0 = 32 * (r % 32); transpose_item(P_w_down + d0, DM, nullptr, P_WDN + (size_t)d0 * FF, FF, 64 * kb, scr, F.lane); }
-    }
-    const int gt = gw * 64 + F.lane, NTH = NGW * 64;
+            transpose_item(P_w_up + sc, FF2, P_norm2_w, P_WUP + (size_t)(32 * nb) * DM, DM, 64 * kb, scr, ((int)threadIdx.x & 63)); continue; } r -= I_UP;
+        { const int kb = r / 32, d0 = 32 * (r % 32); transpose_item(P_w_down + d0, DM, nullptr, P_WDN + (size_t)d0 * FF, FF, 64 * kb, scr, ((int)threadIdx.x & 63)); }
+    }
+    const int gt = gw * 64 + ((int)threadIdx.x & 63), NTH = NGW * 64;
     for (int i = gt; i < (INP - INC) * DM / 8; i += NTH) ((GAS v4u*)(P_WIN + (size_t)INC * DM))[i] = (v4u){0u, 0u, 0u, 0u};
     for (int e = gt; e < 320 * 16; e += NTH) rope_entry(P_ROPE, e);
-    for (int m = gw; m < M; m += NGW) rms_row_to_bf16(m < T0 ? P_xp + (size_t)m * DM : P_xs + (size_t)(m - T0) * DM, P_norm1_w, P_XN + (size_t)m * DM, F.lane);
+    for (int m = gw; m < M; m += NGW) rms_row_to_bf16(m < T0 ? P_xp + (size_t)m * DM : P_xs + (size_t)(m - T0) * DM, P_norm1_w, P_XN + (size_t)m * DM, ((int)threadIdx.x & 63));
 }
 __device__ __forceinline__ void rope8(v4u& w, const float* nw, const float* cs, const float* sn, bool second, float outscale) {
     float x[8] = {bflo(w.x), bfhi(w.x), bflo(w.y), bfhi(w.y), bflo(w.z), bfhi(w.z), bflo(w.w), bfhi(w.w)};
@@ -911,7 +1010,7 @@
     w.x = pk2(o[0], o[1]); w.y = pk2(o[2], o[3]); w.z = pk2(o[4], o[5]); w.w = pk2(o[6], o[7]);
 }
 __device__ __forceinline__ void p2_rope(Frame& F, const Args& A) {
-    const int gw = F.vcu * NWAVES + F.wave, NGW = F.G * NWAVES, lane = F.lane;
+    const int gw = F.vcu * NWAVES + F.wave, NGW = F.G * NWAVES, lane = ((int)threadIdx.x & 63);
     const int sub = lane & 7; const bool second = (sub & 2) != 0, colpart = sub >= 4; const int i0 = 8 * (sub & 1);
     float qw[8], kw[8];
 #pragma unroll
@@ -930,7 +1029,7 @@
 __device__ __forceinline__ void p3_mlstm_naive(Frame& F, const Args& A) {
     LAS float* red = (LAS float*)(F.lds);
     LAS float* dred = red + 1024;
-    const int tid = F.tid, dv = tid & 63, dkg = F.wave;
+    const int tid = ((int)threadIdx.x), dv = tid & 63, dkg = F.wave;
     for (int item = blockIdx.x; item < 17 * 8; item += F.G) {
         const int seq = item >> 3, h = item & 7;
         const int T = seq == 0 ? T0 : T1; const long rowbase = seq == 0 ? 0 : T0 + (long)(seq - 1) * T1;
@@ -973,41 +1072,34 @@
     }
 }
 __device__ __forceinline__ void unpack8(const v4u w, float* x) { x[0] = bflo(w.x); x[1] = bfhi(w.x); x[2] = bflo(w.y); x[3] = bfhi(w.y); x[4] = bflo(w.z); x[5] = bfhi(w.z); x[6] = bflo(w.w); x[7] = bfhi(w.w); }
-__device__ __forceinline__ void conv_chunk(Frame& F, const Args& A, int c) {
-    const int gt = (F.vcu * NWAVES + F.wave) * 64 + F.lane, NTH = F.G * NWAVES * 64;
-    const int Tseq = c == 0 ? T0 : T1;
-    const v4u Z = (v4u){0u, 0u, 0u, 0u};
-    for (int ti = gt; ti < 256 * 352; ti += NTH) {
-        const int cg = ti % 352, seg = ti / 352, j0 = 8 * cg, tile = j0 >> 7, jj = j0 & 127;
-        const int ca = tile * 256 + jj;
-        float wa[3][8], wg[3][8], ba[8], bg[8];
-#pragma unroll
-        for (int j = 0; j < 8; ++j) {
-#pragma unroll
-            for (int tp = 0; tp < 3; ++tp) { wa[tp][j] = P_conv_w[tp * FF2 + j0 + j]; wg[tp][j] = P_conv_w[tp * FF2 + FF + j0 + j]; }
-            ba[j] = P_conv_b[j0 + j]; bg[j] = P_conv_b[FF + j0 + j]; }
-        const int r0 = seg * 64, p0 = r0 & (Tseq - 1);
-        const bf16* Ua = P_U + (size_t)r0 * FF2 + ca; const bf16* Ug = Ua + 128;
-        v4u pa = Z, pg = Z;
-        if (p0 > 0) { pa = *(const GAS v4u*)(Ua - FF2); pg = *(const GAS v4u*)(Ug - FF2); }
-        v4u cua = *(const GAS v4u*)Ua, cug = *(const GAS v4u*)Ug;
-        for (int i = 0; i < 64; ++i) {
-            v4u na = Z, ng = Z;
-            if (i < 63 || p0 + 64 < Tseq) { na = *(const GAS v4u*)(Ua + (size_t)(i + 1) * FF2); ng = *(const GAS v4u*)(Ug + (size_t)(i + 1) * FF2); }
-            float xp[8], xc[8], xn[8], yp[8], yc[8], yn[8], o[8];
-            unpack8(pa, xp); unpack8(cua, xc); unpack8(na, xn); unpack8(pg, yp); unpack8(cug, yc); unpack8(ng, yn);
-#pragma unroll
-            for (int j = 0; j < 8; ++j) { const float a = wa[0][j] * xp[j] + wa[1][j] * xc[j] + wa[2][j] * xn[j] + ba[j];
-                const float g = wg[0][j] * yp[j] + wg[1][j] * yc[j] + wg[2][j] * yn[j] + bg[j]; o[j] = a * g / (1.f + expf(-g)); }
-            v4u w; w.x = pk2(o[0], o[1]); w.y = pk2(o[2], o[3]); w.z = pk2(o[4], o[5]); w.w = pk2(o[6], o[7]);
-            *(GAS v4u*)(P_ACT + (size_t)(r0 + i) * FF + j0) = w;
-            pa = cua; pg = cug; cua = na; cug = ng;
+__device__ __forceinline__ void conv_fixup(Frame& F, const Args& A) {
+    const int gt = (F.vcu * NWAVES + F.wave) * 64 + ((int)threadIdx.x & 63), NTH = F.G * NWAVES * 64;
+    const float* H = P_HALO;
+    for (int ti = gt; ti < 384 * 352; ti += NTH) {
+        const int cg = ti % 352, rr = ti / 352, pm = rr >> 1, e = rr & 1, j0 = 8 * cg;
+        const bool seq_start = (pm == 0) || (pm >= 64 && ((pm - 64) & 7) == 0), seq_end = (pm == 63) || (pm >= 64 && ((pm - 64) & 7) == 7);
+        float cv[2][8];
+#pragma unroll
+        for (int bj = 0; bj < 2; ++bj) {
+#define HROW(p, ee) (H + (((size_t)(p) * 4 + (ee)) * 2 + bj) * FF + j0)
+            const float* pr = e == 0 ? (seq_start ? nullptr : HROW(pm - 1, 3)) : HROW(pm, 2);
+            const float* cu = e == 0 ? HROW(pm, 0) : HROW(pm, 3);
+            const float* nx = e == 0 ? HROW(pm, 1) : (seq_end ? nullptr : HROW(pm + 1, 0));
+#undef HROW
+#pragma unroll
+            for (int j = 0; j < 8; ++j) { const int col = bj * FF + j0 + j;
+                cv[bj][j] = P_conv_w[col] * (pr ? pr[j] : 0.f) + P_conv_w[FF2 + col] * cu[j] + P_conv_w[2 * FF2 + col] * (nx ? nx[j] : 0.f) + P_conv_b[col]; }
         }
+        float o[8];
+#pragma unroll
+        for (int j = 0; j < 8; ++j) o[j] = cv[0][j] * cv[1][j] / (1.f + __expf(-cv[1][j]));
+        v4u w; w.x = pk2(o[0], o[1]); w.y = pk2(o[2], o[3]); w.z = pk2(o[4], o[5]); w.w = pk2(o[6], o[7]);
+        *(GAS v4u*)(P_ACT + (size_t)(256 * pm + (e ? 255 : 0)) * FF + j0) = w;
     }
 }
 __device__ __forceinline__ void p4_attn_naive(Frame& F, const Args& A) {
     LAS bf16* Ks = (LAS bf16*)F.lds; LAS bf16* Vs = Ks + 4096; LAS float* red = (LAS float*)(F.lds + 16384);
-    const int tid = F.tid, qi = tid & 63, part = F.wave;
+    const int tid = ((int)threadIdx.x), qi = tid & 63, part = F.wave;
     for (int item = blockIdx.x; item < (M / 64) * 8; item += F.G) {
         const int h = item & 7, rb = item >> 3; const long row0 = (long)rb * 64;
         const long seqbase = row0 < T0 ? 0 : T0 + ((row0 - T0) / T1) * T1; const int NT = row0 < T0 ? T0 / 64 : T1 / 64;
@@ -1054,7 +1146,7 @@
     }
 }
 __device__ __forceinline__ void final_norm(Frame& F, const Args& A) {
-    const int gw = F.vcu * NWAVES + F.wave, NGW = F.G * NWAVES, lane = F.lane;
+    const int gw = F.vcu * NWAVES + F.wave, NGW = F.G * NWAVES, lane = ((int)threadIdx.x & 63);
     for (int m = gw; m < M; m += NGW) {
         const float ss = wave_sum(lane < 16 ? P_PART2[(size_t)m * 16 + lane] : 0.f);
         const float rinv = 1.f / sqrtf(ss * (1.f / DM) + EPS);
@@ -1067,17 +1159,17 @@
 #ifndef MK_FUSED
 #define MK_FUSED 0
 #endif
-constexpr int NPH = MK_FUSED ? 16 : 10;
+constexpr int NPH = 10;
 __global__ void __launch_bounds__(NWAVES * 64, 2) enc_fwd(Args args) {
     extern __shared__ __attribute__((aligned(16))) unsigned char lds[];
     Frame F;
     F.lds = (LAS unsigned char*)lds;
     F.MISC = (volatile LAS unsigned*)(F.lds + MISC_OFF);
-    F.tid = threadIdx.x; F.lane = F.tid & 63; F.wave = __builtin_amdgcn_readfirstlane(F.tid >> 6);
+    F.wave = __builtin_amdgcn_readfirstlane((int)threadIdx.x >> 6);
     F.G = gridDim.x; { const int bx = blockIdx.x; F.vcu = (F.G % 8 == 0) ? (bx % 8) * (F.G / 8) + bx / 8 : bx; }
     const Args& A = args;
     F.ctl = (gu32*)(args.ws + WS_CTL);
-    for (int u = F.tid; u < (LDS_BYTES - LDSCTL_OFF) / 4; u += NWAVES * 64) ((LAS unsigned*)(F.lds + LDSCTL_OFF))[u] = 0u;
+    for (int u = ((int)threadIdx.x); u < (LDS_BYTES - LDSCTL_OFF) / 4; u += NWAVES * 64) ((LAS unsigned*)(F.lds + LDSCTL_OFF))[u] = 0u;
     __syncthreads();
     const int lo = args.ph_lo, hi = args.ph_hi;
     XcdBarrier bar; bar.bar = (unsigned*)(F.ctl + CW_BAR); bar.x = 0; bar.st = nullptr;
@@ -1102,7 +1194,7 @@
         if (!MLSTM_NAIVE) for (int item = blockIdx.x; item < attn_body::mls::NITEM; item += F.G)
             attn_body::mls::m1_item(item, (const attn_body::bf16*)P_MK, (const attn_body::bf16*)P_MV, P_GT, P_HF, (char*)lds);
         SEAM(2); }
-    if (IN(3)) { if (MLSTM_NAIVE) p3_mlstm_naive(F, A); else attn_body::mls::m2_scan(P_HF, (F.vcu * NWAVES + F.wave) * 64 + F.lane, F.G * NWAVES * 64); SEAM(3); }
+    if (IN(3)) { if (MLSTM_NAIVE) p3_mlstm_naive(F, A); else attn_body::mls::m2_scan(P_HF, (F.vcu * NWAVES + F.wave) * 64 + ((int)threadIdx.x & 63), F.G * NWAVES * 64); SEAM(3); }
 #ifndef ATTN_NAIVE
 #define ATTN_NAIVE 0
 #endif
@@ -1120,32 +1212,20 @@
         pg8::gemm_phase<pg8::EpiRes<true>, pg8::StaticOrder, true, true>(F.lds + RING_OFF, g, S, E);
         SEAM(5);
     }
-#if MK_FUSED
-#define FFN_CHUNK(c, base) do { const int row_off = (c) * 16384; \
-        if (IN(base)) { pg8::Gemm g{P_XN + (size_t)row_off * DM, P_WUP, 16384, FF2, DM}; pg8::StaticOrder S; S.init(16384, FF2, F.G, (int)blockIdx.x); \
-            pg8::EpiUp E{P_U, P_PART1, row_off, FF2}; pg8::gemm_phase<pg8::EpiUp, pg8::StaticOrder, true, true>(F.lds + RING_OFF, g, S, E); SEAM(base); } \
-        if (IN((base) + 1)) { conv_chunk(F, A, (c)); SEAM((base) + 1); } \
-        if (IN((base) + 2)) { pg8::Gemm g{P_ACT, P_WDN, 16384, DM, FF}; pg8::StaticOrder S; S.init(16384, DM, F.G, (int)blockIdx.x); \
-            pg8::EpiRes<false> E{P_out, P_out + (size_t)T0 * DM, P_out, nullptr, P_PART2, row_off}; pg8::gemm_phase<pg8::EpiRes<false>, pg8::StaticOrder, true, true>(F.lds + RING_OFF, g, S, E); SEAM((base) + 2); } } while (0)
-    FFN_CHUNK(0, 6); FFN_CHUNK(1, 9); FFN_CHUNK(2, 12);
-    if (IN(15)) final_norm(F, A);
-#else
-    {
-        const int c = A.chunk, row_off = c * 16384;
-        if (IN(6)) {
-            pg8::Gemm g{P_XN + (size_t)row_off * DM, P_WUP, 16384, FF2, DM}; pg8::StaticOrder S; S.init(16384, FF2, F.G, (int)blockIdx.x);
-            pg8::EpiUp E{P_U, P_PART1, row_off, FF2};
-            pg8::gemm_phase<pg8::EpiUp, pg8::StaticOrder, true, true>(F.lds + RING_OFF, g, S, E);
-        }
-        if (IN(7)) { conv_chunk(F, A, c); }
-        if (IN(8)) {
-            pg8::Gemm g{P_ACT, P_WDN, 16384, DM, FF}; pg8::StaticOrder S; S.init(16384, DM, F.G, (int)blockIdx.x);
-            pg8::EpiRes<false> E{P_out, P_out + (size_t)T0 * DM, P_out, nullptr, P_PART2, row_off};
-            pg8::gemm_phase<pg8::EpiRes<false>, pg8::StaticOrder, true, true>(F.lds + RING_OFF, g, S, E);
-        }
+    if (IN(6)) {
+        pg8::Gemm g{P_XN, P_WUP, M, FF2, DM}; pg8::StaticOrder S; S.init(M, FF2, F.G, (int)blockIdx.x);
+        pg8::EpiUpConv E{P_ACT, P_PART1, P_conv_w, P_conv_b, P_HALO, (PG8_LAS float*)(F.lds + EX_OFF)};
+        pg8::gemm_phase<pg8::EpiUpConv, pg8::StaticOrder, true, true>(F.lds + RING_OFF, g, S, E);
+        SEAM(6);
+    }
+    if (IN(7)) { conv_fixup(F, A); SEAM(7); }
+    if (IN(8)) {
+        pg8::Gemm g{P_ACT, P_WDN, M, DM, FF}; pg8::StaticOrder S; S.init(M, DM, F.G, (int)blockIdx.x);
+        pg8::EpiRes<false> E{P_out, P_out + (size_t)T0 * DM, P_out, nullptr, P_PART2, 0};
+        pg8::gemm_phase<pg8::EpiRes<false>, pg8::StaticOrder, true, true>(F.lds + RING_OFF, g, S, E);
+        SEAM(8);
     }
     if (IN(9)) final_norm(F, A);
-#endif
 #undef IN
 #undef SEAM
 }
@@ -1172,9 +1252,7 @@
     a.ph_lo = 0; a.ph_hi = NPH;
     hipLaunchKernelGGL(enc_fwd, dim3(grid), dim3(NWAVES * 64), LDS_BYTES, stream, a);
 #else
-    for (int ph = 0; ph < 6; ++ph) { a.ph_lo = ph; a.ph_hi = ph + 1; hipLaunchKernelGGL(enc_fwd, dim3(grid), dim3(NWAVES * 64), LDS_BYTES, stream, a); }
-    for (int c = 0; c < 3; ++c) for (int ph = 6; ph < 9; ++ph) { a.ph_lo = ph; a.ph_hi = ph + 1; a.chunk = c; hipLaunchKernelGGL(enc_fwd, dim3(grid), dim3(NWAVES * 64), LDS_BYTES, stream, a); }
-    a.ph_lo = 9; a.ph_hi = 10; a.chunk = 0; hipLaunchKernelGGL(enc_fwd, dim3(grid), dim3(NWAVES * 64), LDS_BYTES, stream, a);
+    for (int ph = 0; ph < NPH; ++ph) { a.ph_lo = ph; a.ph_hi = ph + 1; hipLaunchKernelGGL(enc_fwd, dim3(grid), dim3(NWAVES * 64), LDS_BYTES, stream, a); }
 #endif
     const hipError_t le = hipPeekAtLastError();
     if (le != hipSuccess) fprintf(stderr, "kernel_launch: launch failed: %s\n", hipGetErrorName(le));
```
